# Kernel optimization log

Measured on AMD Instinct MI355X. Metric: run time of the kernel, lower is better.

Reference implementation:

```python
"""One hybrid decoder layer with three parallel causal token-mixer branches.

The branches are a short gated convolution, forgetting attention and memory
cross-attention. They are merged by per-channel sigmoid gates and followed by
a squared-ReLU MLP.

Inputs:
  x   (BATCH, SEQ, D_MODEL)          residual stream
  mem (BATCH, MEM_TOKENS, D_MODEL)   fixed memory tokens
  plus the learned parameters built in setup_inputs().
Output: (BATCH, SEQ, D_MODEL)
"""
import math
import jax, jax.numpy as jnp
from jax import lax

D_MODEL = 2048
BATCH = 2
SEQ = 4096
DEPTH = 1

EPS = 1e-6
BLOCK_Q = 128
CONV_WIDTH = D_MODEL // 2
CONV_TAPS = 3
FOX_HEAD_DIM = 128
FOX_HEADS = (D_MODEL // 2) // FOX_HEAD_DIM
FOX_WIDTH = FOX_HEADS * FOX_HEAD_DIM
MEM_TOKENS = 256
MEM_HEADS = 4
MEM_HEAD_DIM = (D_MODEL // 2) // MEM_HEADS
MEM_WIDTH = MEM_HEADS * MEM_HEAD_DIM
N_BRANCHES = 3
D_FF = 4 * D_MODEL
IN_COLS = 3 * CONV_WIDTH + 3 * FOX_WIDTH + FOX_HEADS + MEM_WIDTH + N_BRANCHES * D_MODEL


def _rms(x, g):
    xf = x.astype(jnp.float32)
    y = xf * lax.rsqrt(jnp.mean(xf * xf, axis=-1, keepdims=True) + EPS)
    return (y * g.astype(jnp.float32)).astype(x.dtype)


def _causal_dwconv(u, w):
    s = u.shape[1]
    up = jnp.pad(u, ((0, 0), (CONV_TAPS - 1, 0), (0, 0)))
    y = w[0] * up[:, 0:s]
    for i in range(1, CONV_TAPS):
        y = y + w[i] * up[:, i:i + s]
    return y


def _forgetting_attention(q, k, v, log_f):
    b, s, h, d = q.shape
    nb = s // BLOCK_Q
    c = jnp.cumsum(log_f, axis=1).transpose(0, 2, 1)
    qh = q.transpose(0, 2, 1, 3)
    kh = k.transpose(0, 2, 1, 3)
    vh = v.transpose(0, 2, 1, 3)
    q_blocks = qh.reshape(b, h, nb, BLOCK_Q, d).transpose(2, 0, 1, 3, 4)
    c_blocks = c.reshape(b, h, nb, BLOCK_Q).transpose(2, 0, 1, 3)
    pos_blocks = jnp.arange(s).reshape(nb, BLOCK_Q)
    kpos = jnp.arange(s)
    scale = 1.0 / math.sqrt(d)

    def one_block(args):
        qb, cb, pb = args
        logits = jnp.einsum('bhqd,bhkd->bhqk', qb, kh,
                            preferred_element_type=jnp.float32) * scale
        logits = logits + (cb[..., None] - c[:, :, None, :])
        logits = jnp.where(pb[:, None] >= kpos[None, :], logits, -jnp.inf)
        p = jax.nn.softmax(logits, axis=-1)
        return jnp.einsum('bhqk,bhkd->bhqd', p.astype(vh.dtype), vh)

    out = lax.map(one_block, (q_blocks, c_blocks, pos_blocks))
    return out.transpose(1, 0, 3, 2, 4).reshape(b, s, h * d)


def _memory_attention(qm, mem, mem_norm_g, w_mem_kv, mem_q_g, mem_k_g):
    b, s, _, _ = qm.shape
    m = mem.shape[1]
    kv = _rms(mem, mem_norm_g) @ w_mem_kv
    km = kv[..., :MEM_WIDTH].reshape(b, m, MEM_HEADS, MEM_HEAD_DIM)
    vm = kv[..., MEM_WIDTH:].reshape(b, m, MEM_HEADS, MEM_HEAD_DIM)
    qm = _rms(qm, mem_q_g)
    km = _rms(km, mem_k_g)
    logits = jnp.einsum('bshd,bmhd->bhsm', qm, km,
                        preferred_element_type=jnp.float32) / math.sqrt(MEM_HEAD_DIM)
    p = jax.nn.softmax(logits, axis=-1)
    out = jnp.einsum('bhsm,bmhd->bshd', p.astype(vm.dtype), vm)
    return out.reshape(b, s, MEM_WIDTH)


def setup_inputs(seed: int = 0) -> dict:
    key = jax.random.key(seed)
    ks = jax.random.split(key, 20)
    f32 = jnp.float32

    def nrm(k, shape, fan_in):
        return jax.random.normal(k, shape, f32) * (fan_in ** -0.5)

    def gain(k, n):
        return 1.0 + 0.02 * jax.random.normal(k, (n,), f32)

    return {
        "x": jax.random.normal(ks[0], (BATCH, SEQ, D_MODEL), f32),
        "mem": jax.random.normal(ks[1], (BATCH, MEM_TOKENS, D_MODEL), f32),
        "norm1_g": gain(ks[2], D_MODEL),
        "w_in": nrm(ks[3], (D_MODEL, IN_COLS), D_MODEL),
        "b_f": jax.random.uniform(ks[4], (FOX_HEADS,), f32, minval=1.0, maxval=4.0),
        "conv_w": nrm(ks[5], (CONV_TAPS, CONV_WIDTH), CONV_TAPS),
        "fox_q_g": gain(ks[6], FOX_HEAD_DIM),
        "fox_k_g": gain(ks[7], FOX_HEAD_DIM),
        "mem_norm_g": gain(ks[8], D_MODEL),
        "w_mem_kv": nrm(ks[9], (D_MODEL, 2 * MEM_WIDTH), D_MODEL),
        "mem_q_g": gain(ks[10], MEM_HEAD_DIM),
        "mem_k_g": gain(ks[11], MEM_HEAD_DIM),
        "w_conv_out": nrm(ks[12], (CONV_WIDTH, D_MODEL), CONV_WIDTH),
        "w_fox_out": nrm(ks[13], (FOX_WIDTH, D_MODEL), FOX_WIDTH),
        "w_mem_out": nrm(ks[14], (MEM_WIDTH, D_MODEL), MEM_WIDTH),
        "w_out": nrm(ks[15], (D_MODEL, D_MODEL), D_MODEL),
        "norm2_g": gain(ks[16], D_MODEL),
        "w_up": nrm(ks[17], (D_MODEL, D_FF), D_MODEL),
        "w_down": nrm(ks[18], (D_FF, D_MODEL), D_FF),
    }


def reference(x, mem, norm1_g, w_in, b_f, conv_w, fox_q_g, fox_k_g, mem_norm_g,
              w_mem_kv, mem_q_g, mem_k_g, w_conv_out, w_fox_out, w_mem_out,
              w_out, norm2_g, w_up, w_down):
    b, s, _ = x.shape
    for _layer in range(DEPTH):
        h = _rms(x, norm1_g)
        proj = h @ w_in
        o = 0
        conv_bg = proj[..., o:o + CONV_WIDTH]; o += CONV_WIDTH
        conv_cg = proj[..., o:o + CONV_WIDTH]; o += CONV_WIDTH
        conv_v = proj[..., o:o + CONV_WIDTH]; o += CONV_WIDTH
        fq = proj[..., o:o + FOX_WIDTH]; o += FOX_WIDTH
        fk = proj[..., o:o + FOX_WIDTH]; o += FOX_WIDTH
        fv = proj[..., o:o + FOX_WIDTH]; o += FOX_WIDTH
        f_logit = proj[..., o:o + FOX_HEADS]; o += FOX_HEADS
        mq = proj[..., o:o + MEM_WIDTH]; o += MEM_WIDTH
        gate_logit = proj[..., o:o + N_BRANCHES * D_MODEL]

        y_conv = conv_bg * _causal_dwconv(conv_cg * conv_v, conv_w)
        o_conv = y_conv @ w_conv_out

        fq = _rms(fq.reshape(b, s, FOX_HEADS, FOX_HEAD_DIM), fox_q_g)
        fk = _rms(fk.reshape(b, s, FOX_HEADS, FOX_HEAD_DIM), fox_k_g)
        fv = fv.reshape(b, s, FOX_HEADS, FOX_HEAD_DIM)
        log_f = jax.nn.log_sigmoid(f_logit.astype(jnp.float32) + b_f.astype(jnp.float32))
        o_fox = _forgetting_attention(fq, fk, fv, log_f) @ w_fox_out

        mq = mq.reshape(b, s, MEM_HEADS, MEM_HEAD_DIM)
        o_mem = _memory_attention(mq, mem, mem_norm_g, w_mem_kv, mem_q_g, mem_k_g) @ w_mem_out

        g = jax.nn.sigmoid(gate_logit).reshape(b, s, N_BRANCHES, D_MODEL)
        merged = g[:, :, 0] * o_conv + g[:, :, 1] * o_fox + g[:, :, 2] * o_mem
        x = x + merged @ w_out

        h2 = _rms(x, norm2_g)
        x = x + jnp.square(jax.nn.relu(h2 @ w_up)) @ w_down
    return x
```

## Files before the change

### kernel.hip

```cpp
#include <hip/hip_runtime.h>
#include <hip/hip_bf16.h>
#include <cstdio>
#include <cstdint>

typedef unsigned short bf16_t;
typedef short bf16x8 __attribute__((ext_vector_type(8)));
typedef float f32x4 __attribute__((ext_vector_type(4)));
typedef float f32x16 __attribute__((ext_vector_type(16)));
typedef unsigned u32x4 __attribute__((ext_vector_type(4)));
typedef unsigned u32x2 __attribute__((ext_vector_type(2)));

constexpr int BATCH = 2, SEQ = 4096, DM = 2048, M = BATCH * SEQ;
constexpr int CW = 1024, FH = 8, FD = 128, MT = 256, MH = 4, MD = 256, DFF = 8192;
constexpr int IN_COLS = 13320, OC_FL = 6144;
constexpr int NPACK = 13312;
constexpr int PJ = 7168;
constexpr int PC_BG = 0, PC_CG = 1024, PC_V = 2048, PC_FQ = 3072, PC_FK = 4096, PC_FV = 5120, PC_MQ = 6144;
constexpr int NG = 6144;
constexpr float EPS = 1e-6f;
constexpr float LOG2E = 1.4426950408889634f;
constexpr float C2F = 0.08838834764831845f * LOG2E;
constexpr float C2M = 0.0625f * LOG2E;

constexpr size_t MiB = 1u << 20;
constexpr size_t WS_CTL = 0;
constexpr size_t WS_WIN = 1 * MiB;
constexpr size_t WS_WC = 61 * MiB;
constexpr size_t WS_WOUT = 73 * MiB;
constexpr size_t WS_WUP = 81 * MiB;
constexpr size_t WS_WDN = 113 * MiB;
constexpr size_t WS_HB = 145 * MiB;
constexpr size_t WS_PROJ = 179 * MiB;
constexpr size_t WS_GATES = 291 * MiB;
constexpr size_t WS_KV = 387 * MiB;
constexpr size_t WS_VMT = 389 * MiB;
constexpr size_t WS_PM = 390 * MiB;
constexpr size_t WS_LF = 406 * MiB;
constexpr size_t WS_NCK = WS_LF + 256 * 1024;
constexpr size_t WS_RV = WS_LF + 512 * 1024;
constexpr size_t WS_SSP = 407 * MiB;
constexpr size_t WS_END = 408 * MiB;
constexpr size_t WS_MERGED = WS_WIN;
constexpr size_t WS_U = WS_PROJ;
constexpr size_t WS_X1B = WS_HB;

__device__ __forceinline__ float bf2f(bf16_t v) { return __uint_as_float(((unsigned)v) << 16); }
__device__ __forceinline__ bf16_t f2bf(float f) { unsigned u = __float_as_uint(f); return (bf16_t)((u + 0x7fffu + ((u >> 16) & 1u)) >> 16); }
__device__ __forceinline__ unsigned pk2(float lo, float hi) { return (unsigned)f2bf(lo) | ((unsigned)f2bf(hi) << 16); }
__device__ __forceinline__ float wave_sum(float v) {
#pragma unroll
    for (int o = 1; o < 64; o <<= 1) v += __shfl_xor(v, o);
    return v;
}
__device__ __forceinline__ float wave_max(float v) {
#pragma unroll
    for (int o = 1; o < 64; o <<= 1) v = fmaxf(v, __shfl_xor(v, o));
    return v;
}
__device__ __forceinline__ void unpack8(u32x4 w, float* v) {
    v[0] = __uint_as_float(w.x << 16); v[1] = __uint_as_float(w.x & 0xffff0000u);
    v[2] = __uint_as_float(w.y << 16); v[3] = __uint_as_float(w.y & 0xffff0000u);
    v[4] = __uint_as_float(w.z << 16); v[5] = __uint_as_float(w.z & 0xffff0000u);
    v[6] = __uint_as_float(w.w << 16); v[7] = __uint_as_float(w.w & 0xffff0000u);
}
__device__ __forceinline__ u32x4 pack8f(const float* v) { u32x4 w; w.x = pk2(v[0], v[1]); w.y = pk2(v[2], v[3]); w.z = pk2(v[4], v[5]); w.w = pk2(v[6], v[7]); return w; }

__device__ __forceinline__ void elem_scan(int bh, int tid, const float* __restrict__ lf, float* __restrict__ nck, __attribute__((address_space(3))) float* xs) {
    const int b = bh >> 3, h = bh & 7, lane = tid & 63, wave = tid >> 6;
    const float* src = lf + ((size_t)b * SEQ + 8 * tid) * 8 + h;
    float v[8];
#pragma unroll
    for (int e = 0; e < 8; ++e) v[e] = src[e * 8];
    float s = 0.f;
#pragma unroll
    for (int e = 0; e < 8; ++e) { s += v[e]; v[e] = s; }
    float incl = s;
#pragma unroll
    for (int o = 1; o < 64; o <<= 1) { const float n = __shfl_up(incl, o); if (lane >= o) incl += n; }
    if (lane == 63) xs[wave] = incl;
    __syncthreads();
    float off = incl - s;
    for (int w = 0; w < wave; ++w) off += xs[w];
    f32x4 o0, o1;
#pragma unroll
    for (int e = 0; e < 4; ++e) { o0[e] = -(off + v[e]) * LOG2E; o1[e] = -(off + v[4 + e]) * LOG2E; }
    float* dst = nck + (size_t)bh * SEQ + 8 * tid;
    *(f32x4*)dst = o0; *(f32x4*)(dst + 4) = o1;
}

namespace pg8 {
#define PG8_LAS __attribute__((address_space(3)))
constexpr int BM = 256, BK = 64, HALF = 128, HTB = HALF * BK * 2, STAGE_BYTES = 8 * HTB, NXCD = 8, WGM = 4;
__host__ __device__ __forceinline__ int lds_byte(int r, int c) { const int st = (r >> 4) * 2 + (c >> 5), rr = r & 15, cc = c & 31, ob = rr * 64 + cc * 2; return st * 1024 + (ob ^ (((ob >> 9) & 1) << 5)); }
__host__ __device__ __forceinline__ void stage_rc(int b, int& R, int& C) { const int st = b / 1024, sb = b % 1024, swz = sb ^ (((sb >> 9) & 1) << 5); R = (st >> 1) * 16 + swz / 64; C = (st & 1) * 32 + (swz % 64) / 2; }
__host__ __device__ __forceinline__ int perm32(int rho) { const int n = rho >> 4, i = rho & 15; return 8 * (i >> 2) + 4 * n + (i & 3); }
struct Unit { unsigned A, B; int pm, pn, seg; };
typedef __amdgpu_buffer_rsrc_t Rsrc;
__device__ __forceinline__ void tile_of(int L, int nM, int nN, int& pm, int& pn) {
    const int nwg = nM * nN; int wgid = L;
    { const int q = nwg / NXCD, r = nwg % NXCD, xcd = wgid % NXCD, off = wgid / NXCD; wgid = (xcd < r ? xcd * (q + 1) : r * (q + 1) + (xcd - r) * q) + off; }
    const int nig = WGM * nN, gid = wgid / nig, fm = gid * WGM, gsz = (nM - fm) < WGM ? (nM - fm) : WGM;
    pm = fm + ((wgid % nig) % gsz); pn = (wgid % nig) / gsz;
}
__device__ __forceinline__ unsigned cvt_pk_bf16(float lo, float hi) { unsigned r; asm volatile("v_cvt_pk_bf16_f32 %0, %1, %2" : "=v"(r) : "v"(lo), "v"(hi)); return r; }
template <class Epi, class Sched, bool ALIGN_EPI = true, bool SP2 = true, bool PEEL = false>
__device__ __forceinline__ void gemm_phase(unsigned char* wsb, PG8_LAS unsigned char* lds, const int lda, const int ldb, const int K, const Sched& S, const Epi& E) {
    int tid_ = threadIdx.x; asm volatile("" : "+v"(tid_));
    asm volatile("" : "+s"(wsb));
    const Rsrc rs = __builtin_amdgcn_make_buffer_rsrc((void*)wsb, 0, -1, 0x00020000);
    const int tid = tid_, wid = __builtin_amdgcn_readfirstlane(tid >> 6), lane = tid & 63, wr = wid >> 2, wc = wid & 3, fr = lane & 15, fq = lane >> 4;
    const int nt = K / BK;
    unsigned voffA[2], voffB[2];
#pragma unroll
    for (int i = 0; i < 2; ++i) { int R, C; stage_rc(tid * 16 + i * 8192, R, C); const int Rb = (R & ~31) + perm32(R & 31);
        voffA[i] = (unsigned)(R * lda + C) * 2u; voffB[i] = (unsigned)(Rb * ldb + C) * 2u; }
    const unsigned kstep = (unsigned)(BK * 2);
    const unsigned hstepA = (unsigned)HALF * lda * 2, hstepB = (unsigned)HALF * ldb * 2;
    const unsigned ldsw = (unsigned)wid * 1024u;
    const int aoff = lds_byte(wr * 64 + fr, fq * 8), boff = lds_byte(wc * 32 + fr, fq * 8);
#define PG8_SA(b, h) (((b) * 2 + (h)) * HTB)
#define PG8_SB(b, h) ((4 + (b) * 2 + (h)) * HTB)
#define PG8_STAGE(bufoff, soff, voff) do { _Pragma("unroll") for (int _i = 0; _i < 2; ++_i) \
        __builtin_amdgcn_raw_ptr_buffer_load_lds(rs, (PG8_LAS void*)(lds + (bufoff) + ldsw + _i * 8192), 16, (int)(voff)[_i], (int)(soff), 0, 0); } while (0)
#define PG8_LDA(dst, b, h) do { _Pragma("unroll") for (int m = 0; m < 4; ++m) _Pragma("unroll") for (int k = 0; k < 2; ++k) dst[m][k] = *(const PG8_LAS bf16x8*)(lds + PG8_SA(b, h) + aoff + m * 2048 + k * 1024); } while (0)
#define PG8_LDB(dst, b, h) do { _Pragma("unroll") for (int n = 0; n < 2; ++n) _Pragma("unroll") for (int k = 0; k < 2; ++k) dst[n][k] = *(const PG8_LAS bf16x8*)(lds + PG8_SB(b, h) + boff + n * 2048 + k * 1024); } while (0)
#define PG8_MMA(ai, bj, At, Bt) do { __builtin_amdgcn_s_setprio(1); _Pragma("unroll") for (int m = 0; m < 4; ++m) _Pragma("unroll") for (int n = 0; n < 2; ++n) _Pragma("unroll") for (int k = 0; k < 2; ++k) \
        acc[ai][bj][m][n] = __builtin_amdgcn_mfma_f32_16x16x32_bf16(Bt[n][k], At[m][k], acc[ai][bj][m][n], 0, 0, 0); __builtin_amdgcn_s_setprio(0); } while (0)
#define PG8_WAIT_V(n) asm volatile("s_waitcnt vmcnt(" #n ")" ::: "memory")
#define PG8_WAIT_L(n) asm volatile("s_waitcnt lgkmcnt(" #n ")" ::: "memory")
#define PG8_BAR __builtin_amdgcn_s_barrier()
#define PG8_SCHED __builtin_amdgcn_sched_barrier(0)
    Unit cur, nxt; int ui = 0;
    if (!S.next(0, cur)) return;
    f32x4 acc[2][2][4][2];
#pragma unroll
    for (int a = 0; a < 2; ++a)
#pragma unroll
        for (int b = 0; b < 2; ++b)
#pragma unroll
            for (int m = 0; m < 4; ++m)
#pragma unroll
                for (int n = 0; n < 2; ++n) acc[a][b][m][n] = (f32x4){0.f, 0.f, 0.f, 0.f};
    bf16x8 At[4][2], B0[2][2], B1[2][2];
    unsigned cA = cur.A, cB = cur.B;
    if constexpr (SP2) {
        PG8_STAGE(PG8_SB(0, 0), cB, voffB); PG8_STAGE(PG8_SB(0, 1), cB + hstepB, voffB); PG8_STAGE(PG8_SA(0, 0), cA, voffA); PG8_STAGE(PG8_SA(0, 1), cA + hstepA, voffA);
        PG8_STAGE(PG8_SB(1, 0), cB + kstep, voffB); PG8_STAGE(PG8_SA(1, 0), cA + kstep, voffA); PG8_STAGE(PG8_SB(1, 1), cB + hstepB + kstep, voffB);
        if (wr == 1) PG8_BAR;
        PG8_WAIT_V(8); PG8_BAR;
        PG8_WAIT_V(6); PG8_BAR;
    } else {
        PG8_STAGE(PG8_SB(0, 0), cB, voffB); PG8_STAGE(PG8_SA(0, 0), cA, voffA); PG8_STAGE(PG8_SB(0, 1), cB + hstepB, voffB); PG8_STAGE(PG8_SA(0, 1), cA + hstepA, voffA);
        if (wr == 1) PG8_BAR;
        PG8_WAIT_V(4); PG8_BAR;
        PG8_STAGE(PG8_SB(1, 0), cB + kstep, voffB); PG8_STAGE(PG8_SA(1, 0), cA + kstep, voffA); PG8_STAGE(PG8_SB(1, 1), cB + hstepB + kstep, voffB);
        PG8_WAIT_V(6); PG8_BAR;
    }
    for (;;) {
        const bool has_next = S.next(ui + 1, nxt);
        const unsigned nA = has_next ? nxt.A : cA, nB = has_next ? nxt.B : cB;
#define PG8_TRIP(t, W) do { \
            const bool last = ((t) == nt - 2); \
            const unsigned a1 = cA + (unsigned)((t) + 1) * kstep; \
            const unsigned a2 = last ? nA : cA + (unsigned)((t) + 2) * kstep, b2 = last ? nB : cB + (unsigned)((t) + 2) * kstep; \
            const unsigned a3 = a2 + kstep, b3 = b2 + kstep; \
            PG8_LDB(B0, 0, 0); PG8_LDB(B1, 0, 1); PG8_SCHED; PG8_LDA(At, 0, 0); PG8_STAGE(PG8_SA(1, 1), a1 + hstepA, voffA); \
            PG8_WAIT_V(W); PG8_WAIT_L(0); PG8_BAR; PG8_MMA(0, 0, At, B0); PG8_MMA(0, 1, At, B1); PG8_BAR; PG8_SCHED; \
            PG8_LDA(At, 0, 1); PG8_STAGE(PG8_SB(0, 0), b2, voffB); PG8_STAGE(PG8_SB(0, 1), b2 + hstepB, voffB); PG8_STAGE(PG8_SA(0, 0), a2, voffA); \
            PG8_WAIT_V(W); PG8_WAIT_L(0); PG8_BAR; PG8_MMA(1, 0, At, B0); PG8_MMA(1, 1, At, B1); PG8_BAR; PG8_SCHED; \
            PG8_LDB(B0, 1, 0); PG8_LDB(B1, 1, 1); PG8_SCHED; PG8_LDA(At, 1, 0); PG8_STAGE(PG8_SA(0, 1), a2 + hstepA, voffA); \
            PG8_WAIT_V(8); PG8_WAIT_L(0); PG8_BAR; PG8_MMA(0, 0, At, B0); PG8_MMA(0, 1, At, B1); PG8_BAR; PG8_SCHED; \
            PG8_LDA(At, 1, 1); PG8_STAGE(PG8_SB(1, 0), b3, voffB); PG8_STAGE(PG8_SB(1, 1), b3 + hstepB, voffB); PG8_STAGE(PG8_SA(1, 0), a3, voffA); \
            PG8_WAIT_V(8); PG8_WAIT_L(0); PG8_BAR; PG8_MMA(1, 0, At, B0); PG8_MMA(1, 1, At, B1); PG8_BAR; PG8_SCHED; } while (0)
        static_assert(SP2, "this build keeps only the two-MFMA-blocks-per-barrier-pair schedule");
        int t0 = 0;
        if constexpr (PEEL) { if (ui > 0) { PG8_TRIP(0, 24); t0 = 2; } }
        for (int t = t0; t < nt; t += 2) PG8_TRIP(t, 8);
#undef PG8_TRIP
        if constexpr (ALIGN_EPI) { if (wr == 0) PG8_BAR; }
        E(acc, cur, wr, wc, fr, fq, lds);
        if (!has_next) break;
#pragma unroll
        for (int a = 0; a < 2; ++a)
#pragma unroll
            for (int b = 0; b < 2; ++b)
#pragma unroll
                for (int m = 0; m < 4; ++m)
#pragma unroll
                    for (int n = 0; n < 2; ++n) acc[a][b][m][n] = (f32x4){0.f, 0.f, 0.f, 0.f};
        cur = nxt; cA = nA; cB = nB; ++ui;
        if constexpr (ALIGN_EPI) { if (wr == 1) PG8_BAR; }
    }
    PG8_WAIT_V(0);
    if constexpr (!ALIGN_EPI) { if (wr == 0) PG8_BAR; }
    PG8_BAR;
#undef PG8_SA
#undef PG8_SB
#undef PG8_STAGE
#undef PG8_LDA
#undef PG8_LDB
#undef PG8_MMA
#undef PG8_WAIT_V
#undef PG8_WAIT_L
#undef PG8_BAR
#undef PG8_SCHED
}
typedef f32x4 Acc[2][2][4][2];
constexpr int XCH_OFF = 131072 + 1024;

struct EpiP1 { bf16_t* proj; bf16_t* gates; bf16_t* kv; bf16_t* vmT; const float* fqg; const float* fkg; const float* mqg; const float* mkg; const float* conv_w;
    __device__ __forceinline__ void operator()(Acc& acc, const Unit& u, int wr, int wc, int fr, int fq, PG8_LAS unsigned char* lds) const {
        asm volatile("" : "+v"(fr), "+v"(fq));
        bf16_t* base; int ldc; int kind = 0; int colt = u.pn * BM;
        if (u.seg == 1) { base = kv; ldc = 2048; kind = 3; }
        else if (u.seg == 2) { base = vmT + (size_t)u.pn * (MD * MT); ldc = MT; colt = 0; }
        else if (u.pn < PJ / BM) { base = proj; ldc = PJ; kind = u.seg >= 4 ? u.seg : ((u.pn >= PC_FQ / BM && u.pn < PC_FV / BM) ? 2 : (u.pn >= PC_MQ / BM ? 3 : 0)); }
        else { base = gates; ldc = NG; colt -= PJ; kind = 1; }
        const int row0 = u.pm + wr * 64 + fr, col0 = colt + wc * 32 + 8 * fq;
        if (kind == 4) {
#pragma unroll
            for (int ai = 0; ai < 2; ++ai) { u32x4 Cq[4][2];
#pragma unroll
                for (int m = 0; m < 4; ++m)
#pragma unroll
                    for (int bj = 0; bj < 2; ++bj) Cq[m][bj] = *(const u32x4*)((const char*)base + (unsigned)((row0 + ai * HALF + m * 16) * PJ + col0 + bj * HALF - (PC_V - PC_CG)) * 2u);
#pragma unroll
                for (int m = 0; m < 4; ++m)
#pragma unroll
                    for (int bj = 0; bj < 2; ++bj) { float g[8]; unpack8(Cq[m][bj], g);
                        f32x4 v0 = acc[ai][bj][m][0], v1 = acc[ai][bj][m][1];
#pragma unroll
                        for (int e = 0; e < 4; ++e) { v0[e] *= g[e]; v1[e] *= g[4 + e]; }
                        u32x4 w; w.x = cvt_pk_bf16(v0[0], v0[1]); w.y = cvt_pk_bf16(v0[2], v0[3]); w.z = cvt_pk_bf16(v1[0], v1[1]); w.w = cvt_pk_bf16(v1[2], v1[3]);
                        *(u32x4*)((char*)base + (unsigned)((row0 + ai * HALF + m * 16) * PJ + col0 + bj * HALF) * 2u) = w; }
                asm volatile("" ::: "memory"); }
            return;
        }
        if (kind == 5) {
            const bool first = (u.pm & (SEQ - 1)) == 0;
#pragma unroll
            for (int bj = 0; bj < 2; ++bj) { const int ch = col0 + bj * HALF;
                const f32x4 k0a = *(const f32x4*)(conv_w + ch), k0b = *(const f32x4*)(conv_w + ch + 4), k1a = *(const f32x4*)(conv_w + CW + ch), k1b = *(const f32x4*)(conv_w + CW + ch + 4),
                            k2a = *(const f32x4*)(conv_w + 2 * CW + ch), k2b = *(const f32x4*)(conv_w + 2 * CW + ch + 4);
#pragma unroll
                for (int ai = 0; ai < 2; ++ai) { u32x4 Uq[4][3];
#pragma unroll
                    for (int m = 0; m < 4; ++m) { const int row = row0 + ai * HALF + m * 16; const unsigned o0 = (unsigned)(row * PJ + PC_V + ch) * 2u;
                        Uq[m][0] = *(const u32x4*)((const char*)base + o0); Uq[m][1] = *(const u32x4*)((const char*)base + (row >= 1 ? o0 - 2u * PJ : o0)); Uq[m][2] = *(const u32x4*)((const char*)base + (row >= 2 ? o0 - 4u * PJ : o0)); }
#pragma unroll
                    for (int m = 0; m < 4; ++m) { const int row = row0 + ai * HALF + m * 16, t = row & (SEQ - 1), lr = ai * HALF + wr * 64 + m * 16 + fr;
                        const u32x4 Z = {0u, 0u, 0u, 0u};
                        float a0[8], a1[8], a2[8]; unpack8(Uq[m][0], a0); unpack8(t >= 1 ? Uq[m][1] : Z, a1); unpack8(t >= 2 ? Uq[m][2] : Z, a2);
                        f32x4 v0 = acc[ai][bj][m][0], v1 = acc[ai][bj][m][1];
#pragma unroll
                        for (int e = 0; e < 4; ++e) { v0[e] *= k2a[e] * a0[e] + k1a[e] * a1[e] + k0a[e] * a2[e]; v1[e] *= k2b[e] * a0[4 + e] + k1b[e] * a1[4 + e] + k0b[e] * a2[4 + e]; }
                        u32x4 w; w.x = cvt_pk_bf16(v0[0], v0[1]); w.y = cvt_pk_bf16(v0[2], v0[3]); w.z = cvt_pk_bf16(v1[0], v1[1]); w.w = cvt_pk_bf16(v1[2], v1[3]);
                        if (first || lr >= 2) *(u32x4*)((char*)base + (unsigned)(row * PJ + ch) * 2u) = w; }
                    asm volatile("" ::: "memory"); } }
            return;
        }
        if (kind >= 2) {
            PG8_LAS float* X = (PG8_LAS float*)(lds + XCH_OFF);
#pragma unroll
            for (int ai = 0; ai < 2; ++ai)
#pragma unroll
                for (int m = 0; m < 4; ++m)
#pragma unroll
                    for (int bj = 0; bj < 2; ++bj) { const f32x4 v0 = acc[ai][bj][m][0], v1 = acc[ai][bj][m][1];
                        float s = (v0[0] * v0[0] + v0[1] * v0[1]) + (v0[2] * v0[2] + v0[3] * v0[3]) + (v1[0] * v1[0] + v1[1] * v1[1]) + (v1[2] * v1[2] + v1[3] * v1[3]);
                        s += __shfl_xor(s, 16); s += __shfl_xor(s, 32);
                        if (fq == 0) X[((ai * HALF + wr * 64 + m * 16 + fr) * 2 + bj) * 4 + wc] = s; }
            asm volatile("s_waitcnt lgkmcnt(0)" ::: "memory"); __builtin_amdgcn_s_barrier(); asm volatile("" ::: "memory");
            const bool isq = u.pn < PC_FK / BM;
            const float inv = kind == 3 ? (1.f / MD) : (1.f / FD);
            f32x4 g[2][2];
            if (kind == 3) { const float* gp = u.seg == 1 ? mkg : mqg; const float sc = u.seg == 1 ? 1.f : C2M;
#pragma unroll
                for (int bj = 0; bj < 2; ++bj) { const int gi = bj * HALF + wc * 32 + 8 * fq; g[bj][0] = *(const f32x4*)(gp + gi) * sc; g[bj][1] = *(const f32x4*)(gp + gi + 4) * sc; }
            } else if (isq) {
                const int gi = wc * 32 + 8 * fq; g[0][0] = *(const f32x4*)(fqg + gi) * C2F; g[0][1] = *(const f32x4*)(fqg + gi + 4) * C2F; g[1][0] = g[0][0]; g[1][1] = g[0][1];
            } else {
                const int gi = wc * 32 + 8 * fq; g[0][0] = *(const f32x4*)(fkg + gi); g[0][1] = *(const f32x4*)(fkg + gi + 4); g[1][0] = g[0][0]; g[1][1] = g[0][1];
            }
#pragma unroll
            for (int ai = 0; ai < 2; ++ai)
#pragma unroll
                for (int m = 0; m < 4; ++m) { const int rl = ai * HALF + wr * 64 + m * 16 + fr;
                    const f32x4 t0 = *(PG8_LAS const f32x4*)(X + rl * 8), t1 = *(PG8_LAS const f32x4*)(X + rl * 8 + 4);
                    float s0 = (t0[0] + t0[1]) + (t0[2] + t0[3]), s1 = (t1[0] + t1[1]) + (t1[2] + t1[3]);
                    if (kind == 3) { s0 += s1; s1 = s0; }
                    const float r0 = rsqrtf(s0 * inv + EPS), r1 = rsqrtf(s1 * inv + EPS);
                    bf16_t* rowp = base + (size_t)(row0 + ai * HALF + m * 16) * ldc + col0;
#pragma unroll
                    for (int bj = 0; bj < 2; ++bj) { const float r = bj ? r1 : r0; const f32x4 v0 = acc[ai][bj][m][0] * g[bj][0] * r, v1 = acc[ai][bj][m][1] * g[bj][1] * r;
                        u32x4 w; w.x = cvt_pk_bf16(v0[0], v0[1]); w.y = cvt_pk_bf16(v0[2], v0[3]); w.z = cvt_pk_bf16(v1[0], v1[1]); w.w = cvt_pk_bf16(v1[2], v1[3]);
                        *(u32x4*)(rowp + bj * HALF) = w; } }
            return;
        }
        const bool sig = kind == 1;
#pragma unroll
        for (int ai = 0; ai < 2; ++ai)
#pragma unroll
            for (int m = 0; m < 4; ++m) { bf16_t* rowp = base + (size_t)(row0 + ai * HALF + m * 16) * ldc + col0;
#pragma unroll
                for (int bj = 0; bj < 2; ++bj) { f32x4 v0 = acc[ai][bj][m][0], v1 = acc[ai][bj][m][1];
                    if (sig) {
#pragma unroll
                        for (int e = 0; e < 4; ++e) { v0[e] = __builtin_amdgcn_rcpf(1.f + __builtin_amdgcn_exp2f(-LOG2E * v0[e])); v1[e] = __builtin_amdgcn_rcpf(1.f + __builtin_amdgcn_exp2f(-LOG2E * v1[e])); } }
                    u32x4 w; w.x = cvt_pk_bf16(v0[0], v0[1]); w.y = cvt_pk_bf16(v0[2], v0[3]); w.z = cvt_pk_bf16(v1[0], v1[1]); w.w = cvt_pk_bf16(v1[2], v1[3]);
                    *(u32x4*)(rowp + bj * HALF) = w; } }
    } };
constexpr int P1_NTRI = BATCH * 17 * 4, P1_NPOOL = (M / BM) * ((NPACK - 3 * CW) / BM) + 16, P1_NUNITS = 3 * P1_NTRI + P1_NPOOL;
struct SchedP1 { unsigned hb, W; int G, c;
    __device__ __forceinline__ bool next(int i, Unit& u) const {
        constexpr int nM = M / BM, nN = (NPACK - 3 * CW) / BM, NMAIN = nM * nN;
        int p;
        if (i < 3) {
            if (c < P1_NTRI) { const int j = c & 3, q = c >> 2, b = q / 17, ti = q - 17 * b;
                u.pm = b * SEQ + (ti < 16 ? 254 * ti : SEQ - BM); u.pn = (i == 0 ? 4 : (i == 1 ? 8 : 0)) + j; u.seg = i == 0 ? 0 : 3 + i;
                u.A = hb + (unsigned)u.pm * DM * 2; u.B = W + (unsigned)u.pn * BM * DM * 2; return true; }
            p = i * (G - P1_NTRI) + (c - P1_NTRI);
        } else p = 3 * (G - P1_NTRI) + (i - 3) * G + c;
        if (p >= 16 + NMAIN) return false;
        if (p >= 16) { int pm, pn; tile_of(p - 16, nM, nN, pm, pn); u.pm = pm * BM; u.pn = pn + 3 * CW / BM; u.seg = 0; u.A = hb + (unsigned)u.pm * DM * 2; u.B = W + (unsigned)u.pn * BM * DM * 2; return true; }
        const int r = p;
        const int b = r >> 3, hm = r & 3;
        if ((r & 4) == 0) { u.seg = 1; u.pm = b * MT; u.pn = hm; u.A = hb + (unsigned)(M + b * MT) * DM * 2; u.B = W + (unsigned)(NPACK + hm * MD) * DM * 2; }
        else { u.seg = 2; u.pm = 0; u.pn = b * MH + hm; u.A = W + (unsigned)(NPACK + MH * MD + hm * MD) * DM * 2; u.B = hb + (unsigned)(M + b * MT) * DM * 2; }
        return true; } };

struct EpiP3 { const bf16_t* gates; bf16_t* tmp; bf16_t* merged;
    __device__ __forceinline__ void operator()(Acc& acc, const Unit& u, int wr, int wc, int fr, int fq, PG8_LAS unsigned char*) const {
        asm volatile("" : "+v"(fr), "+v"(fq));
        const int row0 = u.pm * BM + wr * 64 + fr, col0 = u.pn * BM + wc * 32 + 8 * fq;
#pragma unroll
        for (int ai = 0; ai < 2; ++ai) { u32x4 Gq[4][2], Tq[4][2];
#pragma unroll
            for (int m = 0; m < 4; ++m)
#pragma unroll
                for (int bj = 0; bj < 2; ++bj) { const size_t row = (size_t)(row0 + ai * HALF + m * 16); const int col = col0 + bj * HALF;
                    Gq[m][bj] = *(const u32x4*)(gates + row * NG + u.seg * DM + col); if (u.seg > 0) Tq[m][bj] = *(const u32x4*)(tmp + row * DM + col); }
#pragma unroll
            for (int m = 0; m < 4; ++m)
#pragma unroll
                for (int bj = 0; bj < 2; ++bj) { const size_t row = (size_t)(row0 + ai * HALF + m * 16); const int col = col0 + bj * HALF;
                    float g[8]; unpack8(Gq[m][bj], g);
                    f32x4 v0 = acc[ai][bj][m][0], v1 = acc[ai][bj][m][1];
#pragma unroll
                    for (int e = 0; e < 4; ++e) { v0[e] *= g[e]; v1[e] *= g[4 + e]; }
                    if (u.seg > 0) { float t[8]; unpack8(Tq[m][bj], t);
#pragma unroll
                        for (int e = 0; e < 4; ++e) { v0[e] += t[e]; v1[e] += t[4 + e]; } }
                    u32x4 w; w.x = cvt_pk_bf16(v0[0], v0[1]); w.y = cvt_pk_bf16(v0[2], v0[3]); w.z = cvt_pk_bf16(v1[0], v1[1]); w.w = cvt_pk_bf16(v1[2], v1[3]);
                    if (u.seg < 2) *(u32x4*)(tmp + row * DM + col) = w; else *(u32x4*)(merged + row * DM + col) = w; }
            asm volatile("" ::: "memory"); }
    } };
struct SchedP3 { unsigned proj, Wc; int G, c;
    __device__ __forceinline__ bool next(int i, Unit& u) const {
        const int ti = i / 2, seg = 1 + (i - 2 * ti), L = ti * G + c; constexpr int nM = M / BM, nN = DM / BM;
        if (L >= nM * nN) return false;
        tile_of(L, nM, nN, u.pm, u.pn); u.seg = seg;
        const int acol = seg == 0 ? PC_BG : (seg == 1 ? PC_FQ : PC_MQ);
        u.A = proj + ((unsigned)u.pm * BM * PJ + acol) * 2; u.B = Wc + ((unsigned)seg * DM * 1024 + (unsigned)u.pn * BM * 1024) * 2; return true; } };

struct SchedG { unsigned A, B; int lda, ldb, nM, nN, G, c;
    __device__ __forceinline__ bool next(int i, Unit& u) const {
        const int L = i * G + c; if (L >= nM * nN) return false;
        tile_of(L, nM, nN, u.pm, u.pn); u.seg = 0; u.A = A + (unsigned)u.pm * BM * lda * 2; u.B = B + (unsigned)u.pn * BM * ldb * 2; return true; } };

struct EpiP4 { const float* rv; bf16_t* x1b; float* ssp;
    __device__ __forceinline__ void operator()(Acc& acc, const Unit& u, int wr, int wc, int fr, int fq, PG8_LAS unsigned char*) const {
        asm volatile("" : "+v"(fr), "+v"(fq));
        const int row0 = u.pm * BM + wr * 64 + fr, col0 = u.pn * BM + wc * 32 + 8 * fq;
#pragma unroll
        for (int ai = 0; ai < 2; ++ai) { u32x4 Hq[4][2]; float rr[4];
#pragma unroll
            for (int m = 0; m < 4; ++m) { const size_t row = (size_t)(row0 + ai * HALF + m * 16); rr[m] = rv[row];
#pragma unroll
                for (int bj = 0; bj < 2; ++bj) Hq[m][bj] = *(const u32x4*)(x1b + row * DM + col0 + bj * HALF); }
#pragma unroll
            for (int m = 0; m < 4; ++m) { const size_t row = (size_t)(row0 + ai * HALF + m * 16); float s = 0.f;
#pragma unroll
                for (int bj = 0; bj < 2; ++bj) { float h[8]; unpack8(Hq[m][bj], h);
                    f32x4 v0 = acc[ai][bj][m][0], v1 = acc[ai][bj][m][1];
#pragma unroll
                    for (int e = 0; e < 4; ++e) { v0[e] += h[e] * rr[m]; v1[e] += h[4 + e] * rr[m]; }
                    u32x4 w; w.x = cvt_pk_bf16(v0[0], v0[1]); w.y = cvt_pk_bf16(v0[2], v0[3]); w.z = cvt_pk_bf16(v1[0], v1[1]); w.w = cvt_pk_bf16(v1[2], v1[3]);
                    *(u32x4*)(x1b + row * DM + col0 + bj * HALF) = w;
                    s += (v0[0] * v0[0] + v0[1] * v0[1]) + (v0[2] * v0[2] + v0[3] * v0[3]) + (v1[0] * v1[0] + v1[1] * v1[1]) + (v1[2] * v1[2] + v1[3] * v1[3]); }
                s += __shfl_xor(s, 16); s += __shfl_xor(s, 32);
                if (fq == 0) ssp[row * 32 + u.pn * 4 + wc] = s; }
            asm volatile("" ::: "memory"); }
    } };
struct EpiP5 { const float* ssp; bf16_t* U;
    __device__ __forceinline__ void operator()(Acc& acc, const Unit& u, int wr, int wc, int fr, int fq, PG8_LAS unsigned char*) const {
        const int row0 = u.pm * BM + wr * 64 + fr, col0 = u.pn * BM + wc * 32 + 8 * fq;
#pragma unroll
        for (int ai = 0; ai < 2; ++ai)
#pragma unroll
            for (int m = 0; m < 4; ++m) { const size_t row = (size_t)(row0 + ai * HALF + m * 16);
                const f32x4 p0 = *(const f32x4*)(ssp + row * 32 + fq * 8), p1 = *(const f32x4*)(ssp + row * 32 + fq * 8 + 4);
                float s = (p0[0] + p0[1]) + (p0[2] + p0[3]) + (p1[0] + p1[1]) + (p1[2] + p1[3]);
                s += __shfl_xor(s, 16); s += __shfl_xor(s, 32);
                const float r = rsqrtf(s * (1.f / DM) + EPS);
#pragma unroll
                for (int bj = 0; bj < 2; ++bj) { f32x4 v0 = acc[ai][bj][m][0] * r, v1 = acc[ai][bj][m][1] * r;
#pragma unroll
                    for (int e = 0; e < 4; ++e) { v0[e] = fmaxf(v0[e], 0.f); v0[e] *= v0[e]; v1[e] = fmaxf(v1[e], 0.f); v1[e] *= v1[e]; }
                    u32x4 w; w.x = cvt_pk_bf16(v0[0], v0[1]); w.y = cvt_pk_bf16(v0[2], v0[3]); w.z = cvt_pk_bf16(v1[0], v1[1]); w.w = cvt_pk_bf16(v1[2], v1[3]);
                    *(u32x4*)(U + row * DFF + col0 + bj * HALF) = w; } }
    } };
struct EpiP6 { float* out; const bf16_t* x1b;
    __device__ __forceinline__ void operator()(Acc& acc, const Unit& u, int wr, int wc, int fr, int fq, PG8_LAS unsigned char*) const {
        asm volatile("" : "+v"(fr), "+v"(fq));
        const int row0 = u.pm * BM + wr * 64 + fr, col0 = u.pn * BM + wc * 32 + 8 * fq;
#pragma unroll
        for (int ai = 0; ai < 2; ++ai) { u32x4 Tq[4][2];
#pragma unroll
            for (int m = 0; m < 4; ++m)
#pragma unroll
                for (int bj = 0; bj < 2; ++bj) Tq[m][bj] = *(const u32x4*)(x1b + (size_t)(row0 + ai * HALF + m * 16) * DM + col0 + bj * HALF);
#pragma unroll
            for (int m = 0; m < 4; ++m)
#pragma unroll
                for (int bj = 0; bj < 2; ++bj) { const size_t off = (size_t)(row0 + ai * HALF + m * 16) * DM + col0 + bj * HALF;
                    float t[8]; unpack8(Tq[m][bj], t);
                    f32x4 v0 = acc[ai][bj][m][0], v1 = acc[ai][bj][m][1];
#pragma unroll
                    for (int e = 0; e < 4; ++e) { v0[e] += t[e]; v1[e] += t[4 + e]; }
                    *(f32x4*)(out + off) = v0; *(f32x4*)(out + off + 4) = v1; }
            asm volatile("" ::: "memory"); }
    } };
struct EpiMemS { bf16_t* PM;
    __device__ __forceinline__ void operator()(Acc& acc, const Unit& u, int wr, int wc, int fr, int fq, PG8_LAS unsigned char* lds) const {
        PG8_LAS float* X1 = (PG8_LAS float*)(lds + XCH_OFF); PG8_LAS float* X2 = X1 + 1024;
#pragma unroll
        for (int ai = 0; ai < 2; ++ai)
#pragma unroll
            for (int m = 0; m < 4; ++m) { float v = -INFINITY;
#pragma unroll
                for (int bj = 0; bj < 2; ++bj)
#pragma unroll
                    for (int n = 0; n < 2; ++n)
#pragma unroll
                        for (int e = 0; e < 4; ++e) v = fmaxf(v, acc[ai][bj][m][n][e]);
                v = fmaxf(v, __shfl_xor(v, 16)); v = fmaxf(v, __shfl_xor(v, 32));
                if (fq == 0) X1[(ai * HALF + wr * 64 + m * 16 + fr) * 4 + wc] = v; }
        asm volatile("s_waitcnt lgkmcnt(0)" ::: "memory"); __builtin_amdgcn_s_barrier(); asm volatile("" ::: "memory");
#pragma unroll
        for (int ai = 0; ai < 2; ++ai)
#pragma unroll
            for (int m = 0; m < 4; ++m) { const int rl = ai * HALF + wr * 64 + m * 16 + fr;
                const f32x4 t = *(PG8_LAS const f32x4*)(X1 + rl * 4); const float mx = fmaxf(fmaxf(t[0], t[1]), fmaxf(t[2], t[3]));
                float s = 0.f;
#pragma unroll
                for (int bj = 0; bj < 2; ++bj)
#pragma unroll
                    for (int n = 0; n < 2; ++n)
#pragma unroll
                        for (int e = 0; e < 4; ++e) { const float p = __builtin_amdgcn_exp2f(acc[ai][bj][m][n][e] - mx); acc[ai][bj][m][n][e] = p; s += p; }
                s += __shfl_xor(s, 16); s += __shfl_xor(s, 32);
                if (fq == 0) X2[rl * 4 + wc] = s; }
        asm volatile("s_waitcnt lgkmcnt(0)" ::: "memory"); __builtin_amdgcn_s_barrier(); asm volatile("" ::: "memory");
        const int row0 = u.pm * BM, col0 = u.seg * MT + wc * 32 + 8 * fq;
#pragma unroll
        for (int ai = 0; ai < 2; ++ai)
#pragma unroll
            for (int m = 0; m < 4; ++m) { const int rl = ai * HALF + wr * 64 + m * 16 + fr;
                const f32x4 t = *(PG8_LAS const f32x4*)(X2 + rl * 4); const float r = 1.f / ((t[0] + t[1]) + (t[2] + t[3]));
#pragma unroll
                for (int bj = 0; bj < 2; ++bj) { const f32x4 v0 = acc[ai][bj][m][0] * r, v1 = acc[ai][bj][m][1] * r;
                    u32x4 w; w.x = cvt_pk_bf16(v0[0], v0[1]); w.y = cvt_pk_bf16(v0[2], v0[3]); w.z = cvt_pk_bf16(v1[0], v1[1]); w.w = cvt_pk_bf16(v1[2], v1[3]);
                    *(u32x4*)(PM + (size_t)(row0 + rl) * 1024 + col0 + bj * HALF) = w; } }
    } };
struct EpiPlain { bf16_t* base; int ldc;
    __device__ __forceinline__ void operator()(Acc& acc, const Unit& u, int wr, int wc, int fr, int fq, PG8_LAS unsigned char*) const {
        const int row0 = u.pm * BM + wr * 64 + fr, col0 = u.pn * BM + wc * 32 + 8 * fq;
#pragma unroll
        for (int ai = 0; ai < 2; ++ai)
#pragma unroll
            for (int m = 0; m < 4; ++m) { bf16_t* rowp = base + (size_t)(row0 + ai * HALF + m * 16) * ldc + col0;
#pragma unroll
                for (int bj = 0; bj < 2; ++bj) { const f32x4 v0 = acc[ai][bj][m][0], v1 = acc[ai][bj][m][1];
                    u32x4 w; w.x = cvt_pk_bf16(v0[0], v0[1]); w.y = cvt_pk_bf16(v0[2], v0[3]); w.z = cvt_pk_bf16(v1[0], v1[1]); w.w = cvt_pk_bf16(v1[2], v1[3]);
                    *(u32x4*)(rowp + bj * HALF) = w; } }
    } };
struct SchedOne { Unit u; __device__ __forceinline__ bool next(int i, Unit& o) const { if (i) return false; o = u; return true; } };
}


namespace fox {
#define FLAS __attribute__((address_space(3)))
constexpr int NW = 8, QBLK = 32, KVBLK = 64, QB = NW * QBLK, D = 128;
constexpr int SHM_V = KVBLK * D * 2, SHM_K = KVBLK * D * 2;
constexpr int OFF_V = 0, OFF_K = 2 * SHM_V, OFF_WS = OFF_K + 2 * SHM_K, OFF_C = OFF_WS + NW * 64 * 4, LDS_NEED = OFF_C + SEQ * 4;
constexpr float THR2 = 8.f * LOG2E;
#define KSWZ(row, colB) ((row) * 256 + ((colB) ^ (((row) & 7) << 4)))
#define SBAR() __builtin_amdgcn_sched_barrier(0)
__device__ __forceinline__ int v_st(int k, int c) { const int kk = (k & ~0xC) | ((k & 4) << 1) | ((k & 8) >> 1); return ((kk >> 3) * 4 + (c >> 5)) * 512 + ((kk & 7) * 32 + (c & 31)) * 2; }
__device__ __forceinline__ int v_rd_base(int lane) { return ((lane & 3) << 3) | (((lane >> 2) & 3) << 6) | (((lane >> 4) & 1) << 5) | (((lane >> 5) & 1) << 8); }
constexpr int v_rd_off(int d0, int ks, int half) { return d0 * 512 + ks * 4096 + half * 2048; }
__device__ __forceinline__ int crow(int r, int hi) { return (r & 3) + 8 * (r >> 2) + 4 * hi; }
__device__ __forceinline__ unsigned cvtpk(float lo, float hi) { unsigned r; asm volatile("v_cvt_pk_bf16_f32 %0, %1, %2" : "=v"(r) : "v"(lo), "v"(hi)); return r; }
typedef short s16x4 __attribute__((ext_vector_type(4)));
__device__ __forceinline__ void mask_tile(f32x16& p0, f32x16& p1, int dq) {
    const float NEG = -__builtin_inff();
#pragma unroll
    for (int r = 0; r < 16; ++r) { const int c = (r & 3) + 8 * (r >> 2); if (dq - c < 0) p0[r] = NEG; if (dq - c - 32 < 0) p1[r] = NEG; }
}
__device__ __forceinline__ void partialSM(f32x16& p0, f32x16& p1, float& m_reg, float& mn, float& alpha) {
    float pmax = p0[0];
#pragma unroll
    for (int r = 1; r < 16; ++r) pmax = fmaxf(pmax, p0[r]);
#pragma unroll
    for (int r = 0; r < 16; ++r) pmax = fmaxf(pmax, p1[r]);
    { auto rr = __builtin_amdgcn_permlane32_swap(__float_as_uint(pmax), __float_as_uint(pmax), false, false);
      pmax = fmaxf(__uint_as_float(rr[0]), __uint_as_float(rr[1])); }
    if (__builtin_expect(__all((pmax - m_reg) <= THR2), 1)) { mn = m_reg; alpha = 1.f; }
    else { mn = fmaxf(m_reg, pmax); alpha = __builtin_amdgcn_exp2f(m_reg - mn); m_reg = mn; }
#pragma unroll
    for (int r = 0; r < 16; ++r) p0[r] = p0[r] - mn;
#pragma unroll
    for (int r = 0; r < 16; ++r) p1[r] = p1[r] - mn;
#pragma unroll
    for (int r = 0; r < 16; ++r) p0[r] = __builtin_amdgcn_exp2f(p0[r]);
}
__device__ __forceinline__ void finishSM(f32x16& p0, f32x16& p1, float alpha, float& l_reg, bf16x8& pa0, bf16x8& pa1, bf16x8& pa2, bf16x8& pa3) {
#pragma unroll
    for (int r = 0; r < 16; ++r) p1[r] = __builtin_amdgcn_exp2f(p1[r]);
    float ps = 0;
#pragma unroll
    for (int r = 0; r < 16; ++r) ps += p0[r];
#pragma unroll
    for (int r = 0; r < 16; ++r) ps += p1[r];
    { auto rr = __builtin_amdgcn_permlane32_swap(__float_as_uint(ps), __float_as_uint(ps), false, false);
      ps = __uint_as_float(rr[0]) + __uint_as_float(rr[1]); }
    l_reg = l_reg * alpha + ps;
#define PK4(P, B_, OUT) do { unsigned a0 = cvtpk(P[B_+0], P[B_+1]), a1 = cvtpk(P[B_+2], P[B_+3]);                          \
        unsigned b0 = cvtpk(P[B_+4], P[B_+5]), b1 = cvtpk(P[B_+6], P[B_+7]);                                             \
        auto r0 = __builtin_amdgcn_permlane32_swap(a0, b0, false, false); auto r1 = __builtin_amdgcn_permlane32_swap(a1, b1, false, false); \
        u32x4 w = {r0[0], r1[0], r0[1], r1[1]}; OUT = __builtin_bit_cast(bf16x8, w); } while (0)
    PK4(p0, 0, pa0); PK4(p0, 8, pa1); PK4(p1, 0, pa2); PK4(p1, 8, pa3);
#undef PK4
}
template <int KB>
__device__ __forceinline__ void qkt(f32x16& p0, f32x16& p1, FLAS const char* K_lds, FLAS const float* ctile, int r32, int hi, const bf16x8* qr) {
    FLAS const float* cl = ctile + 4 * hi;
#pragma unroll
    for (int g = 0; g < 4; ++g) { const f32x4 a = *(FLAS const f32x4*)(cl + 8 * g), b = *(FLAS const f32x4*)(cl + 32 + 8 * g);
#pragma unroll
        for (int e = 0; e < 4; ++e) { p0[4 * g + e] = a[e]; p1[4 * g + e] = b[e]; } }
    FLAS const char* kb[4];
#pragma unroll
    for (int dd = 0; dd < 4; ++dd) kb[dd] = K_lds + KB * SHM_K + KSWZ(r32, (dd * 16 + hi * 8) * 2);
#pragma unroll
    for (int d0 = 0; d0 < 8; ++d0) { FLAS const char* a = kb[d0 & 3] + (d0 >> 2) * 128;
        const bf16x8 b0 = *(FLAS const bf16x8*)(a);
        const bf16x8 b1 = *(FLAS const bf16x8*)(a + 32 * 256);
        p0 = __builtin_amdgcn_mfma_f32_32x32x16_bf16(b0, qr[d0], p0, 0, 0, 0);
        p1 = __builtin_amdgcn_mfma_f32_32x32x16_bf16(b1, qr[d0], p1, 0, 0, 0); }
}
template <int VB>
__device__ __forceinline__ void pv_tile(f32x16* o, int vb0, bf16x8 pa0, bf16x8 pa1, bf16x8 pa2, bf16x8 pa3) {
#define TRRD(dst, off) asm volatile("ds_read_b64_tr_b16 %0, %1 offset:%2" : "=&v"(dst) : "v"(vb0), "i"(off) : "memory")
#define PV_D0(d0) do { s16x4 l0, l1, l2, l3, h0, h1, h2, h3; constexpr int b_ = OFF_V + VB * SHM_V + v_rd_off(d0, 0, 0); \
        TRRD(l0, b_); TRRD(h0, b_ + 2048); TRRD(l1, b_ + 4096); TRRD(h1, b_ + 6144); TRRD(l2, b_ + 8192); TRRD(h2, b_ + 10240); TRRD(l3, b_ + 12288); TRRD(h3, b_ + 14336); \
        asm volatile("s_waitcnt lgkmcnt(0)" ::: "memory"); SBAR();   \
        o[d0] = __builtin_amdgcn_mfma_f32_32x32x16_bf16(pa0, (bf16x8){l0[0], l0[1], l0[2], l0[3], h0[0], h0[1], h0[2], h0[3]}, o[d0], 0, 0, 0);   \
        o[d0] = __builtin_amdgcn_mfma_f32_32x32x16_bf16(pa1, (bf16x8){l1[0], l1[1], l1[2], l1[3], h1[0], h1[1], h1[2], h1[3]}, o[d0], 0, 0, 0);   \
        o[d0] = __builtin_amdgcn_mfma_f32_32x32x16_bf16(pa2, (bf16x8){l2[0], l2[1], l2[2], l2[3], h2[0], h2[1], h2[2], h2[3]}, o[d0], 0, 0, 0);   \
        o[d0] = __builtin_amdgcn_mfma_f32_32x32x16_bf16(pa3, (bf16x8){l3[0], l3[1], l3[2], l3[3], h3[0], h3[1], h3[2], h3[3]}, o[d0], 0, 0, 0); } while (0)
    PV_D0(0); PV_D0(1); PV_D0(2); PV_D0(3);
#undef PV_D0
#undef TRRD
}
struct BlockRef { bf16_t* base; int P0; };
struct Seam { bf16x8 qr[8]; bf16x8 st_v0, st_v1, st_k0, st_k1; };
#define VMW() asm volatile("s_waitcnt vmcnt(0)" ::: "memory")
#define VMWN(n) asm volatile("s_waitcnt vmcnt(%0)" :: "i"(n) : "memory")
#define LD8(p) (*(const bf16x8*)(p))
#define FRESH(t_) int t_ = threadIdx.x; asm volatile("" : "+v"(t_))
#define SLOAD_H(Bp, k0) do { FRESH(t_); const unsigned toff_ = (unsigned)((t_ >> 4) * PJ + (t_ & 15) * 8); const bf16_t* tk_ = (Bp) + PC_FK + (size_t)(k0) * PJ; const bf16_t* tv_ = (Bp) + PC_FV + (size_t)(k0) * PJ; \
        S.st_v0 = LD8(tv_ + toff_); S.st_v1 = LD8(tv_ + 32 * PJ + toff_); S.st_k0 = LD8(tk_ + toff_); S.st_k1 = LD8(tk_ + 32 * PJ + toff_); } while (0)
#define SWRITE_HK(bf) do { FRESH(t_); const int kws_ = KSWZ(t_ >> 4, (t_ & 15) * 16); *(FLAS bf16x8*)(K_lds + (bf) * SHM_K + kws_) = S.st_k0; *(FLAS bf16x8*)(K_lds + (bf) * SHM_K + kws_ + 32 * 256) = S.st_k1; } while (0)
#define SWRITE_HV(bf) do { FRESH(t_); const int vst0_ = v_st(t_ >> 4, (t_ & 15) * 8), vst1_ = v_st(32 + (t_ >> 4), (t_ & 15) * 8); *(FLAS bf16x8*)(V_lds + (bf) * SHM_V + vst0_) = S.st_v0; *(FLAS bf16x8*)(V_lds + (bf) * SHM_V + vst1_) = S.st_v1; } while (0)
#define SWRITE_H(bf) do { SWRITE_HV(bf); SWRITE_HK(bf); } while (0)
__device__ __forceinline__ int prime(const BlockRef& cur, const float* nck, const float* fqg, const float* fkg, FLAS char* lds, Seam& S) {
    int tid_ = threadIdx.x; asm volatile("" : "+v"(tid_));
    const int tid = tid_, wid = __builtin_amdgcn_readfirstlane(tid >> 6), lane = tid & 63, r32 = lane & 31, hi = lane >> 5;
    FLAS char* K_lds = lds + OFF_K; FLAS float* C_lds = (FLAS float*)(lds + OFF_C);
    const unsigned qoff = (unsigned)(r32 * PJ + hi * 8);
    { const f32x4 c0 = *(const f32x4*)(nck + 4 * tid), c1 = *(const f32x4*)(nck + 2048 + 4 * tid); *(FLAS f32x4*)(C_lds + 4 * tid) = c0; *(FLAS f32x4*)(C_lds + 2048 + 4 * tid) = c1; }
#pragma unroll
    for (int d0 = 0; d0 < 8; ++d0) S.qr[d0] = LD8(cur.base + PC_FQ + (size_t)(cur.P0 + wid * QBLK) * PJ + d0 * 16 + qoff);
    __syncthreads();
    const float gq = fmaxf(fabsf(fqg[lane]), fabsf(fqg[lane + 64])), gk = fmaxf(fabsf(fkg[lane]), fabsf(fkg[lane + 64]));
    const float thresh = 2.f * (1.02f * C2F * FD * wave_max(gq) * wave_max(gk)) + 40.f;
    const float cP0 = C_lds[cur.P0], ct = C_lds[64 * lane + 63];
    const int j_lo = __builtin_amdgcn_readfirstlane(__popcll(__ballot(cP0 - ct > thresh)));
    SLOAD_H(cur.base, j_lo * KVBLK); VMW(); SWRITE_HK(0);
    __syncthreads();
    return j_lo;
}
__device__ __forceinline__ void block(const BlockRef& cur, const int j_lo, FLAS char* lds, Seam& S) {
    int tid_ = threadIdx.x; asm volatile("" : "+v"(tid_));
    const int tid = tid_, wid = __builtin_amdgcn_readfirstlane(tid >> 6), lane = tid & 63, r32 = lane & 31, hi = lane >> 5;
    const int NT = cur.P0 / KVBLK + 4 - j_lo;
    const int qlo = cur.P0 + wid * QBLK;
    FLAS char* V_lds = lds + OFF_V; FLAS char* K_lds = lds + OFF_K; FLAS float* C_lds = (FLAS float*)(lds + OFF_C);
    FLAS float* ws = (FLAS float*)(lds + OFF_WS) + wid * 64; FLAS float* li_l = ws; FLAS float* al_l = ws + 32;
    float m_reg = -1e30f, l_reg = 0; f32x16 o[4] = {};
    const bf16_t* Bh = cur.base;
#define RESC(a) do { if (__any((a) < 1.f)) { if (hi == 0) al_l[r32] = (a); asm volatile("s_waitcnt lgkmcnt(0)" ::: "memory");              \
                     _Pragma("unroll") for (int d_ = 0; d_ < 4; ++d_) _Pragma("unroll") for (int r = 0; r < 16; ++r) o[d_][r] *= al_l[crow(r, hi)]; } } while (0)
#define KBASE(t) ((j_lo + (t)) * KVBLK)
#define MASKT(P0_, P1_, t) do { const int kb_ = KBASE(t); if (kb_ + KVBLK - 1 > qlo) { FRESH(tm_); mask_tile(P0_, P1_, qlo + (tm_ & 31) - 4 * ((tm_ >> 5) & 1) - kb_); } } while (0)
#define VB0() ({ FRESH(tv_); (int)(uintptr_t)lds + v_rd_base(tv_ & 63); })
    f32x16 pA0, pA1, pB0, pB1; float mnA, mnB, alA, alB; bf16x8 pa0, pa1, pa2, pa3;
    SWRITE_HV(0); SBAR();
    if (NT > 1) { SLOAD_H(Bh, KBASE(1)); }
    SBAR(); qkt<0>(pA0, pA1, K_lds, C_lds + KBASE(0), r32, hi, S.qr);
    MASKT(pA0, pA1, 0); partialSM(pA0, pA1, m_reg, mnA, alA);
    if (NT > 1) { VMW(); SWRITE_H(1); }
    __syncthreads();
#define HALF_STEP(PX0, PX1, mnX, alX, PY0, PY1, alY, t, KB, VB, SB) do {                                                      \
        SBAR(); qkt<KB>(PX0, PX1, K_lds, C_lds + KBASE(t), r32, hi, S.qr);                                                    \
        finishSM(PY0, PY1, alY, l_reg, pa0, pa1, pa2, pa3); SBAR();                                                           \
        if ((t) + 1 < NT) { SLOAD_H(Bh, KBASE((t) + 1)); SBAR(); }                                                            \
        pv_tile<VB>(o, VB0(), pa0, pa1, pa2, pa3); MASKT(PX0, PX1, (t)); partialSM(PX0, PX1, m_reg, mnX, alX);                   \
        __syncthreads();                                                                                                      \
        if ((t) + 1 < NT) { VMW(); SWRITE_H(SB); }                                                                            \
        RESC(alX); __syncthreads(); } while (0)
    for (int t = 1; t + 1 < NT; t += 2) {
        HALF_STEP(pB0, pB1, mnB, alB, pA0, pA1, alA, t, 1, 0, 0);
        HALF_STEP(pA0, pA1, mnA, alA, pB0, pB1, alB, t + 1, 0, 1, 1);
    }
    const bool even = (NT & 1) == 0;
    if (even) { SBAR(); qkt<1>(pB0, pB1, K_lds, C_lds + KBASE(NT - 1), r32, hi, S.qr); SBAR(); }
    finishSM(pA0, pA1, alA, l_reg, pa0, pa1, pa2, pa3); SBAR();
    pv_tile<0>(o, VB0(), pa0, pa1, pa2, pa3);
    if (even) { MASKT(pB0, pB1, NT - 1); partialSM(pB0, pB1, m_reg, mnB, alB); __syncthreads(); RESC(alB);
        finishSM(pB0, pB1, alB, l_reg, pa0, pa1, pa2, pa3); SBAR(); pv_tile<1>(o, VB0(), pa0, pa1, pa2, pa3); }
    if (hi == 0) li_l[r32] = l_reg; asm volatile("s_waitcnt lgkmcnt(0)" ::: "memory");
    float rli[16];
#pragma unroll
    for (int r = 0; r < 16; ++r) rli[r] = __builtin_amdgcn_rcpf(li_l[crow(r, hi)]);
    bf16_t* Ow = cur.base + PC_FQ + (size_t)(cur.P0 + wid * QBLK) * PJ;
#pragma unroll
    for (int r = 0; r < 16; ++r) { const int orow = crow(r, hi);
#pragma unroll
        for (int d0 = 0; d0 < 4; ++d0) { const float v = o[d0][r] * rli[r];
            const float vn = __shfl_xor(v, 1);
            if ((r32 & 1) == 0) *(unsigned*)(Ow + (unsigned)(orow * PJ + d0 * 32 + r32)) = cvtpk(v, vn); } }
    __syncthreads();
#undef RESC
#undef KBASE
#undef MASKT
#undef VB0
#undef HALF_STEP
}
#undef VMW
#undef VMWN
#undef LD8
#undef SLOAD_H
#undef SWRITE_HK
#undef SWRITE_HV
#undef SWRITE_H
#undef FRESH
#undef SBAR
#undef KSWZ
__device__ __forceinline__ void phase_item(FLAS char* lds, bf16_t* proj, const float* nck, const float* fqg, const float* fkg, int bh, int qb) {
    Seam S;
    const BlockRef cur{proj + (size_t)(bh >> 3) * SEQ * PJ + (bh & 7) * FD, qb * QB};
    const int j_lo = prime(cur, nck + (size_t)bh * SEQ, fqg, fkg, lds, S);
    block(cur, j_lo, lds, S);
}
}

constexpr int NWAVES = 8, LDS_BYTES = 147456, RING_BYTES = 131072, MISC_OFF = RING_BYTES + 320;
#define GAS __attribute__((address_space(1)))
#define LAS __attribute__((address_space(3)))
#define XB_TMO      128
#define XB_XCNT(j)  (256  + 64 * (j))
#define XB_XSUB(j)  (1280 + 64 * (j))
#define XB_XGEN(j)  (2304 + 64 * (j))
#define XB_TOP      3328
#define XB_TOPGEN   3392
#define XCD_BAR_WORDS 3456
#define XB_SPIN_CAP (1u << 18)
__device__ __forceinline__ unsigned xb_ld(unsigned* p)              { return __hip_atomic_load(p, __ATOMIC_RELAXED, __HIP_MEMORY_SCOPE_AGENT); }
__device__ __forceinline__ unsigned xb_add(unsigned* p, unsigned v) { return __hip_atomic_fetch_add(p, v, __ATOMIC_RELAXED, __HIP_MEMORY_SCOPE_AGENT); }
__device__ __forceinline__ unsigned xb_xcc_id() { return (unsigned)__builtin_amdgcn_s_getreg((3 << 11) | 20) & 0xFu; }
#define XB_SPIN(cond, bar) do { unsigned _sp = 0; while (cond) { __builtin_amdgcn_s_sleep(1); \
    if ((++_sp & 255u) == 0u) { if (xb_ld(&(bar)[XB_TMO])) break; if (_sp > XB_SPIN_CAP) { atomicAdd(&(bar)[XB_TMO], 1u); break; } } } } while (0)
struct XcdBarrier { unsigned* bar; unsigned x; volatile LAS unsigned* st; };
__device__ __forceinline__ XcdBarrier xcd_barrier_post(unsigned* bar, volatile LAS unsigned* st) {
    XcdBarrier b; b.bar = bar; b.x = xb_xcc_id(); b.st = st;
    if (threadIdx.x == 0) (void)xb_add(&bar[XB_XCNT(b.x)], 1u);
    return b;
}
__device__ __forceinline__ void xcd_barrier_complete(unsigned* bar, unsigned x, unsigned& nloc, unsigned& nx) {
    const unsigned G = gridDim.x * gridDim.y * gridDim.z;
    unsigned sum, cnt, mine, sp = 0u;
    for (;;) {
        sum = 0u; cnt = 0u; mine = 0u;
#pragma unroll
        for (unsigned j = 0; j < 16; ++j) { const unsigned c = xb_ld(&bar[XB_XCNT(j)]); sum += c; cnt += (c > 0u) ? 1u : 0u; mine = (j == x) ? c : mine; }
        if (sum == G) break;
        __builtin_amdgcn_s_sleep(1);
        if ((++sp & 255u) == 0u) { if (xb_ld(&bar[XB_TMO])) break; if (sp > XB_SPIN_CAP) { atomicAdd(&bar[XB_TMO], 1u); break; } }
    }
    nloc = mine > 0u ? mine : 1u; nx = cnt > 0u ? cnt : 1u;
}
__device__ __forceinline__ void xcd_barrier(const XcdBarrier& b) {
    asm volatile("s_waitcnt vmcnt(0)" ::: "memory");
    __syncthreads();
    if (threadIdx.x == 0) {
        unsigned* bar = b.bar;
        __builtin_amdgcn_s_waitcnt(0);
        unsigned nloc = b.st[0], nx = b.st[1];
        if (nloc == 0u) { xcd_barrier_complete(bar, b.x, nloc, nx); b.st[0] = nloc; b.st[1] = nx; }
        const unsigned old = xb_add(&bar[XB_XSUB(b.x)], 1u);
        const unsigned gen = old / nloc;
        if (old + 1u == (gen + 1u) * nloc) {
            __builtin_amdgcn_fence(__ATOMIC_RELEASE, "agent");
            asm volatile("s_waitcnt vmcnt(0)" ::: "memory");
            const unsigned og = xb_add(&bar[XB_TOP], 1u);
            const unsigned tg = og / nx;
            if (og + 1u == (tg + 1u) * nx) xb_add(&bar[XB_TOPGEN], 1u);
            else XB_SPIN(xb_ld(&bar[XB_TOPGEN]) == tg, bar);
            __builtin_amdgcn_fence(__ATOMIC_ACQUIRE, "agent");
            xb_add(&bar[XB_XGEN(b.x)], 1u);
            asm volatile("s_waitcnt vmcnt(0)" ::: "memory");
        } else {
            XB_SPIN(xb_ld(&bar[XB_XGEN(b.x)]) == gen, bar);
            __builtin_amdgcn_fence(__ATOMIC_ACQUIRE, "agent");
            asm volatile("s_waitcnt vmcnt(0)" ::: "memory");
        }
    }
    __syncthreads();
}

struct TrRegs { f32x4 v[16]; };
__device__ __forceinline__ void p0_tr_load(TrRegs& R, const float* __restrict__ W, int ldw, int nblk, int remap, int item, int lane) {
    const int kb = item / nblk, nb = item - kb * nblk, k0 = 64 * kb, n0 = 64 * nb;
    const int src0 = n0 + ((remap && n0 >= OC_FL) ? 8 : 0);
    const int kr = lane >> 4, nc = (lane & 15) * 4;
    const float* wp = W + (size_t)(k0 + 2 * kr) * ldw + src0 + nc;
#pragma unroll
    for (int i = 0; i < 8; ++i) { R.v[2 * i] = __builtin_nontemporal_load((const f32x4*)(wp + (size_t)(8 * i) * ldw)); R.v[2 * i + 1] = __builtin_nontemporal_load((const f32x4*)(wp + (size_t)(8 * i + 1) * ldw)); }
}
__device__ __forceinline__ void p0_tr_store(const TrRegs& R, int K, int nblk, const float* __restrict__ g, bf16_t* __restrict__ WT, int row_off, LAS unsigned* scr, int item, int lane) {
    const int kb = item / nblk, nb = item - kb * nblk, k0 = 64 * kb, n0 = 64 * nb;
    const int kr = lane >> 4, nc = (lane & 15) * 4;
#pragma unroll
    for (int i = 0; i < 8; ++i) {
        float g0 = 1.f, g1 = 1.f; if (g) { g0 = g[k0 + 8 * i + 2 * kr]; g1 = g[k0 + 8 * i + 2 * kr + 1]; }
        const int kp = 4 * i + kr;
#pragma unroll
        for (int e = 0; e < 4; ++e) scr[(nc + e) * 33 + kp] = pk2(R.v[2 * i][e] * g0, R.v[2 * i + 1][e] * g1);
    }
    asm volatile("s_waitcnt lgkmcnt(0)" ::: "memory");
    const int cch = lane & 7;
#pragma unroll
    for (int j = 0; j < 8; ++j) { const int n = (lane >> 3) + 8 * j; const LAS unsigned* s = scr + n * 33 + 4 * cch;
        u32x4 o; o.x = s[0]; o.y = s[1]; o.z = s[2]; o.w = s[3];
        *(u32x4*)(WT + (size_t)(row_off + n0 + n) * K + k0 + 8 * cch) = o; }
    asm volatile("s_waitcnt lgkmcnt(0)" ::: "memory");
}
__device__ __forceinline__ void p0_transpose_item(const float* __restrict__ W, int ldw, int K, int nblk, const float* __restrict__ g, bf16_t* __restrict__ WT, int row_off, int remap, LAS unsigned* scr, int item, int lane) {
    TrRegs R; p0_tr_load(R, W, ldw, nblk, remap, item, lane); p0_tr_store(R, K, nblk, g, WT, row_off, scr, item, lane);
}
struct RowRegs { f32x4 v[8]; };
__device__ __forceinline__ void p0_row_load(RowRegs& R, int row, int lane, const float* __restrict__ x, const float* __restrict__ mem) {
    const float* src = row < M ? x + (size_t)row * DM : mem + (size_t)(row - M) * DM;
#pragma unroll
    for (int j = 0; j < 8; ++j) R.v[j] = __builtin_nontemporal_load((const f32x4*)(src + 256 * j + 4 * lane));
}
__device__ __forceinline__ void p0_row_proc(const RowRegs& R, int row, int lane, const float* __restrict__ b_f, bf16_t* __restrict__ hb, float* __restrict__ lf, float* __restrict__ rv, const LAS float* wfs) {
    const bool is_x = row < M;
    float ss = 0.f;
#pragma unroll
    for (int j = 0; j < 8; ++j) ss += R.v[j].x * R.v[j].x + R.v[j].y * R.v[j].y + R.v[j].z * R.v[j].z + R.v[j].w * R.v[j].w;
    ss = wave_sum(ss);
    const float r = rsqrtf(ss * (1.f / DM) + EPS);
    if (is_x && lane == 0) rv[row] = sqrtf(ss * (1.f / DM) + EPS);
    bf16_t* dst = hb + (size_t)row * DM;
#pragma unroll
    for (int j = 0; j < 8; ++j) { u32x2 w; w.x = pk2(R.v[j].x * r, R.v[j].y * r); w.y = pk2(R.v[j].z * r, R.v[j].w * r); *(u32x2*)(dst + 256 * j + 4 * lane) = w; }
    if (is_x) {
        float a[8] = {0.f, 0.f, 0.f, 0.f, 0.f, 0.f, 0.f, 0.f};
#pragma unroll
        for (int j = 0; j < 8; ++j)
#pragma unroll
            for (int e = 0; e < 4; ++e) {
                const float xv = R.v[j][e];
                const f32x4 w0 = *(const LAS f32x4*)(wfs + ((((j * 4 + e) * 2 + 0) * 64 + lane) * 4));
                const f32x4 w1 = *(const LAS f32x4*)(wfs + ((((j * 4 + e) * 2 + 1) * 64 + lane) * 4));
                a[0] += xv * w0.x; a[1] += xv * w0.y; a[2] += xv * w0.z; a[3] += xv * w0.w;
                a[4] += xv * w1.x; a[5] += xv * w1.y; a[6] += xv * w1.z; a[7] += xv * w1.w;
            }
#pragma unroll
        for (int cc = 0; cc < 8; ++cc) a[cc] = wave_sum(a[cc]);
        if (lane < 8) {
            float z = 0.f;
#pragma unroll
            for (int cc = 0; cc < 8; ++cc) z = (lane == cc) ? a[cc] : z;
            z = z * r + b_f[lane];
            const float ls = (z >= 0.f) ? -log1pf(expf(-z)) : z - log1pf(expf(z));
            lf[(size_t)row * 8 + lane] = ls;
        }
    }
}

struct Args { const float* in[19]; float* out; unsigned char* ws; int ph_lo, ph_hi; };
constexpr int NPH = 8;
__global__ void __launch_bounds__(NWAVES * 64, 2) mega(Args a) {
    extern __shared__ __attribute__((aligned(16))) unsigned char lds_raw[];
    PG8_LAS unsigned char* lds = (PG8_LAS unsigned char*)lds_raw;
    unsigned char* ws = a.ws;
    const int G = gridDim.x, c = blockIdx.x;
#define FRESH_TID() int tid = threadIdx.x; asm volatile("" : "+v"(tid)); const int lane = tid & 63; const int wave = __builtin_amdgcn_readfirstlane(tid >> 6); (void)lane; (void)wave;
    bf16_t* hb = (bf16_t*)(ws + WS_HB); bf16_t* proj = (bf16_t*)(ws + WS_PROJ); bf16_t* gates = (bf16_t*)(ws + WS_GATES); bf16_t* kv = (bf16_t*)(ws + WS_KV); bf16_t* vmT = (bf16_t*)(ws + WS_VMT); bf16_t* PM = (bf16_t*)(ws + WS_PM);
    float* lf = (float*)(ws + WS_LF); float* nck = (float*)(ws + WS_NCK);
    float* ssp = (float*)(ws + WS_SSP); bf16_t* merged = (bf16_t*)(ws + WS_MERGED); bf16_t* U = (bf16_t*)(ws + WS_U); bf16_t* x1b = (bf16_t*)(ws + WS_X1B);
    volatile LAS unsigned* MISC = (volatile LAS unsigned*)(lds + MISC_OFF);
    if (threadIdx.x < 32) MISC[threadIdx.x] = 0u;
    __syncthreads();
    const bool multi = (a.ph_hi - a.ph_lo) > 1;
    XcdBarrier bar; bar.bar = (unsigned*)(ws + WS_CTL); bar.x = 0; bar.st = nullptr;
    if (multi) bar = xcd_barrier_post((unsigned*)(ws + WS_CTL), MISC + 8);
#define IN(k) (a.ph_lo <= (k) && (k) < a.ph_hi)
#define SEAM(k) do { if (IN(k) && IN((k) + 1)) xcd_barrier(bar); } while (0)
    if (IN(0)) {
        FRESH_TID();
        const float* x = a.in[0]; const float* mem = a.in[1]; const float* g1 = a.in[2]; const float* w_in = a.in[3]; const float* b_f = a.in[4];
        __syncthreads();
        LAS float* wfs = (LAS float*)lds;
        const int gw = c * NWAVES + wave, ngw = G * NWAVES;
        RowRegs cur; int row = gw;
        if (row < M + BATCH * MT) p0_row_load(cur, row, lane, x, mem);
        { f32x4 wa[4], wb[4]; float gg[4];
#pragma unroll
          for (int e = 0; e < 4; ++e) { const int k = 4 * tid + e; const float* p = w_in + (size_t)k * IN_COLS + OC_FL; wa[e] = *(const f32x4*)p; wb[e] = *(const f32x4*)(p + 4); gg[e] = g1[k]; }
          const int j = tid >> 6, l = tid & 63;
#pragma unroll
          for (int e = 0; e < 4; ++e) { *(LAS f32x4*)(wfs + ((((j * 4 + e) * 2 + 0) * 64 + l) * 4)) = wa[e] * gg[e]; *(LAS f32x4*)(wfs + ((((j * 4 + e) * 2 + 1) * 64 + l) * 4)) = wb[e] * gg[e]; } }
        __syncthreads();
        while (row < M + BATCH * MT) {
            RowRegs nxt; const int nrow = row + ngw;
            if (nrow < M + BATCH * MT) p0_row_load(nxt, nrow, lane, x, mem);
            p0_row_proc(cur, row, lane, b_f, hb, lf, (float*)(ws + WS_RV), wfs);
            cur = nxt; row = nrow;
        }
        __syncthreads();
        LAS unsigned* scr = (LAS unsigned*)(lds + wave * 8448);
        bf16_t* WinT = (bf16_t*)(ws + WS_WIN);
        constexpr int I_IN = (DM / 64) * (NPACK / 64), I_KV = (DM / 64) * (2048 / 64);
        constexpr int NITEMS = I_IN + I_KV;
        {
            TrRegs cur_t; int it = gw;
            if (it < NITEMS) { if (it < I_IN) p0_tr_load(cur_t, w_in, IN_COLS, NPACK / 64, 1, it, lane); else p0_tr_load(cur_t, a.in[9], 2048, 2048 / 64, 0, it - I_IN, lane); }
            while (it < NITEMS) {
                TrRegs nxt_t; const int nit = it + ngw;
                if (nit < NITEMS) { if (nit < I_IN) p0_tr_load(nxt_t, w_in, IN_COLS, NPACK / 64, 1, nit, lane); else p0_tr_load(nxt_t, a.in[9], 2048, 2048 / 64, 0, nit - I_IN, lane); }
                if (it < I_IN) p0_tr_store(cur_t, DM, NPACK / 64, g1, WinT, 0, scr, it, lane); else p0_tr_store(cur_t, DM, 2048 / 64, a.in[8], WinT, NPACK, scr, it - I_IN, lane);
                cur_t = nxt_t; it = nit;
            }
        }
    }
    SEAM(0);
    if (IN(1)) { pg8::SchedP1 S{(unsigned)WS_HB, (unsigned)WS_WIN, G, c}; pg8::EpiP1 E{proj, gates, kv, vmT, a.in[6], a.in[7], a.in[10], a.in[11], a.in[5]}; pg8::gemm_phase<pg8::EpiP1, pg8::SchedP1, true, true, true>(ws, lds, DM, DM, DM, S, E);
        constexpr int NUNITS1 = pg8::P1_NUNITS;
        const int nfull = NUNITS1 % G;
        if (nfull == 0 || c >= nfull) {
            FRESH_TID();
            const int f = nfull ? c - nfull : c, nf = nfull ? G - nfull : G;
            for (int bh = f; bh < BATCH * FH; bh += nf) { elem_scan(bh, tid, lf, nck, (LAS float*)(lds + pg8::XCH_OFF)); __syncthreads(); }
            LAS unsigned* scr = (LAS unsigned*)(lds + wave * 8448);
            constexpr int I_C3 = 3 * (1024 / 64) * (DM / 64), I_O = (DM / 64) * (DM / 64), I_UP = (DM / 64) * (DFF / 64), I_ALL = I_C3 + I_O + I_UP;
#define TC_DESC(r, src, ldw, K, nblk, g, dst, it) do { \
                if ((r) < I_C3) { const int s_ = (r) / (I_C3 / 3); src = 12 + s_; ldw = DM; K = 1024; nblk = DM / 64; g = 0; dst = WS_WC + (size_t)s_ * DM * 1024 * 2; it = (r) - s_ * (I_C3 / 3); } \
                else if ((r) < I_C3 + I_O) { src = 15; ldw = DM; K = DM; nblk = DM / 64; g = 0; dst = WS_WOUT; it = (r) - I_C3; } \
                else { src = 17; ldw = DFF; K = DM; nblk = DFF / 64; g = 1; dst = WS_WUP; it = (r) - I_C3 - I_O; } } while (0)
            struct TcD { int src, ld, K, nb, g, it; size_t dst; };
            const int stride = nf * NWAVES;
            TrRegs t0, t1, t2; TcD d0{12, DM, 1024, DM / 64, 0, 0, WS_WC}, d1 = d0, d2 = d0;
            int r0 = f * NWAVES + wave, r1 = r0 + stride, r2 = r1 + stride;
            if (r0 < I_ALL) { TC_DESC(r0, d0.src, d0.ld, d0.K, d0.nb, d0.g, d0.dst, d0.it); p0_tr_load(t0, a.in[d0.src], d0.ld, d0.nb, 0, d0.it, lane); }
            if (r1 < I_ALL) { TC_DESC(r1, d1.src, d1.ld, d1.K, d1.nb, d1.g, d1.dst, d1.it); p0_tr_load(t1, a.in[d1.src], d1.ld, d1.nb, 0, d1.it, lane); }
#pragma unroll 1
            while (r0 < I_ALL) {
                if (r2 < I_ALL) { TC_DESC(r2, d2.src, d2.ld, d2.K, d2.nb, d2.g, d2.dst, d2.it); p0_tr_load(t2, a.in[d2.src], d2.ld, d2.nb, 0, d2.it, lane); }
                p0_tr_store(t0, d0.K, d0.nb, d0.g ? a.in[16] : nullptr, (bf16_t*)(ws + d0.dst), 0, scr, d0.it, lane);
                t0 = t1; d0 = d1; r0 = r1; t1 = t2; d1 = d2; r1 = r2; r2 += stride;
            }
#undef TC_DESC
        }
    }
    SEAM(1);
    if (IN(3)) {
        constexpr int Q_FOX = 256, Q_CONV = Q_FOX + 256, Q_MEM = Q_CONV + 128, Q_END = Q_MEM + 256;
        unsigned* qctr = (unsigned*)(ws + WS_CTL) + 4096;
#pragma unroll 1
        for (;;) {
            __syncthreads();
            int moff = MISC_OFF + 64; asm volatile("" : "+s"(moff));
            volatile LAS unsigned* mbox = (volatile LAS unsigned*)(lds + moff);
            if (threadIdx.x == 0) *mbox = atomicAdd(qctr, 1u);
            __syncthreads();
            const int it = __builtin_amdgcn_readfirstlane((int)*mbox);
            if (it >= Q_END) break;
            if (it < Q_FOX) fox::phase_item((FLAS char*)lds, proj, nck, a.in[6], a.in[7], it & 15, 15 - (it >> 4));
            else if (it < Q_CONV) { const int L = it - Q_FOX; pg8::Unit u; u.pm = L >> 3; u.pn = L & 7; u.seg = 0;
                u.A = (unsigned)WS_PROJ + ((unsigned)u.pm * 256 * PJ + PC_BG) * 2; u.B = (unsigned)WS_WC + (unsigned)u.pn * 256 * 1024 * 2;
                pg8::SchedOne S{u}; pg8::EpiP3 E{gates, (bf16_t*)a.out, merged}; pg8::gemm_phase(ws, lds, PJ, 1024, 1024, S, E); }
            else if (it < Q_MEM) { const int f = it - Q_CONV, b = f >> 6, hm = (f >> 4) & 3, qb = f & 15;
                { pg8::Unit u; u.pm = b * 16 + qb; u.pn = 0; u.seg = hm;
                  u.A = (unsigned)WS_PROJ + ((unsigned)u.pm * 256 * PJ + PC_MQ + hm * MD) * 2; u.B = (unsigned)WS_KV + ((unsigned)b * MT * 2048 + hm * MD) * 2;
                  pg8::SchedOne S{u}; pg8::EpiMemS E{PM}; pg8::gemm_phase(ws, lds, PJ, 2048, MD, S, E); }
                { pg8::Unit u; u.pm = b * 16 + qb; u.pn = 0; u.seg = hm;
                  u.A = (unsigned)WS_PM + ((unsigned)u.pm * 256 * 1024 + hm * MT) * 2; u.B = (unsigned)WS_VMT + (unsigned)(b * MH + hm) * MD * MT * 2;
                  pg8::SchedOne S{u}; pg8::EpiPlain E{proj + PC_MQ + hm * MD, PJ}; pg8::gemm_phase(ws, lds, 1024, MT, MT, S, E); } }
            else { FRESH_TID();
                LAS unsigned* scr = (LAS unsigned*)(lds + wave * 8448);
                const int i0 = (it - Q_MEM) * 16 + wave * 2;
                TrRegs ta, tb; p0_tr_load(ta, a.in[18], DM, DM / 64, 0, i0, lane); p0_tr_load(tb, a.in[18], DM, DM / 64, 0, i0 + 1, lane);
                p0_tr_store(ta, DFF, DM / 64, nullptr, (bf16_t*)(ws + WS_WDN), 0, scr, i0, lane); p0_tr_store(tb, DFF, DM / 64, nullptr, (bf16_t*)(ws + WS_WDN), 0, scr, i0 + 1, lane); }
        }
    }
    SEAM(3);
    if (IN(4)) { pg8::SchedP3 S{(unsigned)WS_PROJ, (unsigned)WS_WC, G, c}; pg8::EpiP3 E{gates, (bf16_t*)a.out, merged}; pg8::gemm_phase(ws, lds, PJ, 1024, 1024, S, E); }
    SEAM(4);
    if (IN(5)) { pg8::SchedG S{(unsigned)WS_MERGED, (unsigned)WS_WOUT, DM, DM, M / 256, DM / 256, G, c}; pg8::EpiP4 E{(const float*)(ws + WS_RV), x1b, ssp}; pg8::gemm_phase(ws, lds, DM, DM, DM, S, E); }
    SEAM(5);
    if (IN(6)) { pg8::SchedG S{(unsigned)WS_X1B, (unsigned)WS_WUP, DM, DM, M / 256, DFF / 256, G, c}; pg8::EpiP5 E{ssp, U}; pg8::gemm_phase<pg8::EpiP5, pg8::SchedG, true, true, true>(ws, lds, DM, DM, DM, S, E); }
    SEAM(6);
    if (IN(7)) { pg8::SchedG S{(unsigned)WS_U, (unsigned)WS_WDN, DFF, DFF, M / 256, DM / 256, G, c}; pg8::EpiP6 E{a.out, x1b}; pg8::gemm_phase(ws, lds, DFF, DFF, DFF, S, E); }
#undef IN
#undef SEAM
}

#ifndef N_LAUNCHES
#define N_LAUNCHES 1
#endif
extern "C" void kernel_launch(void* const* d_in, const int* in_sizes, int n_in, void* d_out, int out_size, void* d_ws, size_t ws_size, hipStream_t stream) {
    if (n_in != 19 || in_sizes[0] != M * DM || out_size != M * DM || ws_size < WS_END) {
        fprintf(stderr, "kernel_launch: unexpected shapes (n_in %d, in0 %d, out %d, ws %zu < %zu)\n", n_in, n_in > 0 ? in_sizes[0] : -1, out_size, ws_size, (size_t)WS_END); return; }
    static bool attr = false; static int grid = 256;
    if (!attr) { attr = true;
        if (hipFuncSetAttribute((const void*)mega, hipFuncAttributeMaxDynamicSharedMemorySize, LDS_BYTES) != hipSuccess) fprintf(stderr, "kernel_launch: hipFuncSetAttribute(mega) failed\n");
        int dev = 0, cus = 0; if (hipGetDevice(&dev) == hipSuccess && hipDeviceGetAttribute(&cus, hipDeviceAttributeMultiprocessorCount, dev) == hipSuccess && cus > 0) grid = cus; }
    if (grid < pg8::P1_NTRI) { fprintf(stderr, "kernel_launch: grid %d < %d conv-branch unit triples\n", grid, pg8::P1_NTRI); return; }
    Args ka{}; for (int i = 0; i < 19; ++i) ka.in[i] = (const float*)d_in[i]; ka.out = (float*)d_out; ka.ws = (unsigned char*)d_ws;
    if (N_LAUNCHES == 1) {
        (void)hipMemsetAsync((char*)d_ws + WS_CTL, 0, 65536, stream);
        ka.ph_lo = 0; ka.ph_hi = NPH; hipLaunchKernelGGL(mega, dim3(grid), dim3(NWAVES * 64), LDS_BYTES, stream, ka);
    } else {
        for (int p = 0; p < NPH; ++p) { ka.ph_lo = p; ka.ph_hi = p + 1; hipLaunchKernelGGL(mega, dim3(grid), dim3(NWAVES * 64), LDS_BYTES, stream, ka); }
    }
}
```

Before: 1.082 ms.

## Fuse branch merge into segmented K-loop, quantize gates to bytes, rework projection schedule

Several ideas land together. The separate conv-output GEMM and three-pass merge become one segmented GEMM: three K-segments (conv, fox, mem) are accumulated in one pass, with the accumulator rescaled between segments by ratios of 8-bit sigmoid gates, so the temp round-trips go away. Gates are now stored as uint8 instead of bf16, and the conv epilogue reuses neighbour rows through DPP rotates instead of extra global loads. The projection phase gets an aligned static unit map with dynamic dealing, an early-ready counter and boundary-row fixups, and weight transposes are moved into the attention queue. This adds gate quantization error and requires exactly 256 workgroups.

```diff
diff --git a/kernel.hip b/kernel.hip
--- a/kernel.hip
+++ b/kernel.hip
@@ -39,6 +39,7 @@
 constexpr size_t WS_NCK = WS_LF + 256 * 1024;
 constexpr size_t WS_RV = WS_LF + 512 * 1024;
 constexpr size_t WS_SSP = 407 * MiB;
+constexpr size_t WS_BGE = WS_LF + 768 * 1024;
 constexpr size_t WS_END = 408 * MiB;
 constexpr size_t WS_MERGED = WS_WIN;
 constexpr size_t WS_U = WS_PROJ;
@@ -103,8 +104,9 @@
     pm = fm + ((wgid % nig) % gsz); pn = (wgid % nig) / gsz;
 }
 __device__ __forceinline__ unsigned cvt_pk_bf16(float lo, float hi) { unsigned r; asm volatile("v_cvt_pk_bf16_f32 %0, %1, %2" : "=v"(r) : "v"(lo), "v"(hi)); return r; }
-template <class Epi, class Sched, bool ALIGN_EPI = true, bool SP2 = true, bool PEEL = false>
-__device__ __forceinline__ void gemm_phase(unsigned char* wsb, PG8_LAS unsigned char* lds, const int lda, const int ldb, const int K, const Sched& S, const Epi& E) {
+template <class S> struct sched_has_ready { template <class T> static char f(decltype(&T::ready)); template <class T> static long f(...); static constexpr bool value = sizeof(f<S>(nullptr)) == 1; };
+template <class Epi, class Sched, bool ALIGN_EPI = true, bool SP2 = true, bool PEEL = false, int NSEG = 1>
+__device__ __forceinline__ void gemm_phase(unsigned char* wsb, PG8_LAS unsigned char* lds, const int lda, const int ldb, const int K, const Sched& S, const Epi& E, const unsigned segA = 0u, const unsigned segB = 0u) {
     int tid_ = threadIdx.x; asm volatile("" : "+v"(tid_));
     asm volatile("" : "+s"(wsb));
     const Rsrc rs = __builtin_amdgcn_make_buffer_rsrc((void*)wsb, 0, -1, 0x00020000);
@@ -158,11 +160,12 @@
     }
     for (;;) {
         const bool has_next = S.next(ui + 1, nxt);
-        const unsigned nA = has_next ? nxt.A : cA, nB = has_next ? nxt.B : cB;
-#define PG8_TRIP(t, W) do { \
+        const unsigned dmy = (unsigned)(nt - 2) * kstep;
+        const unsigned nA = has_next ? nxt.A : cA + dmy, nB = has_next ? nxt.B : cB + dmy;
+#define PG8_TRIP(t, W, BA, BB, NA, NB) do { \
             const bool last = ((t) == nt - 2); \
-            const unsigned a1 = cA + (unsigned)((t) + 1) * kstep; \
-            const unsigned a2 = last ? nA : cA + (unsigned)((t) + 2) * kstep, b2 = last ? nB : cB + (unsigned)((t) + 2) * kstep; \
+            const unsigned a1 = (BA) + (unsigned)((t) + 1) * kstep; \
+            const unsigned a2 = last ? (NA) : (BA) + (unsigned)((t) + 2) * kstep, b2 = last ? (NB) : (BB) + (unsigned)((t) + 2) * kstep; \
             const unsigned a3 = a2 + kstep, b3 = b2 + kstep; \
             PG8_LDB(B0, 0, 0); PG8_LDB(B1, 0, 1); PG8_SCHED; PG8_LDA(At, 0, 0); PG8_STAGE(PG8_SA(1, 1), a1 + hstepA, voffA); \
             PG8_WAIT_V(W); PG8_WAIT_L(0); PG8_BAR; PG8_MMA(0, 0, At, B0); PG8_MMA(0, 1, At, B1); PG8_BAR; PG8_SCHED; \
@@ -173,12 +176,24 @@
             PG8_LDA(At, 1, 1); PG8_STAGE(PG8_SB(1, 0), b3, voffB); PG8_STAGE(PG8_SB(1, 1), b3 + hstepB, voffB); PG8_STAGE(PG8_SA(1, 0), a3, voffA); \
             PG8_WAIT_V(8); PG8_WAIT_L(0); PG8_BAR; PG8_MMA(1, 0, At, B0); PG8_MMA(1, 1, At, B1); PG8_BAR; PG8_SCHED; } while (0)
         static_assert(SP2, "this build keeps only the two-MFMA-blocks-per-barrier-pair schedule");
-        int t0 = 0;
-        if constexpr (PEEL) { if (ui > 0) { PG8_TRIP(0, 24); t0 = 2; } }
-        for (int t = t0; t < nt; t += 2) PG8_TRIP(t, 8);
+        if constexpr (NSEG == 1) {
+            int t0 = 0;
+            if constexpr (PEEL) { if (ui > 0) { PG8_TRIP(0, 24, cA, cB, nA, nB); t0 = 2; } }
+            for (int t = t0; t < nt; t += 2) PG8_TRIP(t, 8, cA, cB, nA, nB);
+        } else {
+            static_assert(!PEEL || NSEG == 1, "segmented units are not peeled");
+#pragma unroll 1
+            for (int sg = 0; sg < NSEG; ++sg) {
+                if (sg) E.mid(acc, cur, sg, wr, wc, fr, fq);
+                const unsigned sA = cA + (unsigned)sg * segA, sB = cB + (unsigned)sg * segB;
+                const unsigned xA = sg == NSEG - 1 ? nA : sA + segA, xB = sg == NSEG - 1 ? nB : sB + segB;
+                for (int t = 0; t < nt; t += 2) PG8_TRIP(t, 8, sA, sB, xA, xB);
+            }
+        }
 #undef PG8_TRIP
         if constexpr (ALIGN_EPI) { if (wr == 0) PG8_BAR; }
         E(acc, cur, wr, wc, fr, fq, lds);
+        if constexpr (sched_has_ready<Sched>::value) { if (ui == Sched::READY_UNIT) { PG8_WAIT_V(0); PG8_BAR; S.ready(); } }
         if (!has_next) break;
 #pragma unroll
         for (int a = 0; a < 2; ++a)
@@ -208,14 +223,14 @@
 typedef f32x4 Acc[2][2][4][2];
 constexpr int XCH_OFF = 131072 + 1024;
 
-struct EpiP1 { bf16_t* proj; bf16_t* gates; bf16_t* kv; bf16_t* vmT; const float* fqg; const float* fkg; const float* mqg; const float* mkg; const float* conv_w;
+struct EpiP1 { bf16_t* proj; unsigned char* gates; bf16_t* kv; bf16_t* vmT; const float* fqg; const float* fkg; const float* mqg; const float* mkg; const float* conv_w;
     __device__ __forceinline__ void operator()(Acc& acc, const Unit& u, int wr, int wc, int fr, int fq, PG8_LAS unsigned char* lds) const {
         asm volatile("" : "+v"(fr), "+v"(fq));
         bf16_t* base; int ldc; int kind = 0; int colt = u.pn * BM;
         if (u.seg == 1) { base = kv; ldc = 2048; kind = 3; }
         else if (u.seg == 2) { base = vmT + (size_t)u.pn * (MD * MT); ldc = MT; colt = 0; }
         else if (u.pn < PJ / BM) { base = proj; ldc = PJ; kind = u.seg >= 4 ? u.seg : ((u.pn >= PC_FQ / BM && u.pn < PC_FV / BM) ? 2 : (u.pn >= PC_MQ / BM ? 3 : 0)); }
-        else { base = gates; ldc = NG; colt -= PJ; kind = 1; }
+        else { base = proj; ldc = NG; colt -= PJ; kind = 1; }
         const int row0 = u.pm + wr * 64 + fr, col0 = colt + wc * 32 + 8 * fq;
         if (kind == 4) {
 #pragma unroll
@@ -238,25 +253,39 @@
         }
         if (kind == 5) {
             const bool first = (u.pm & (SEQ - 1)) == 0;
+            if (!first && wr == 0 && fr < 2) {
+#pragma unroll
+                for (int bj = 0; bj < 2; ++bj) { const f32x4 b0 = acc[0][bj][0][0], b1 = acc[0][bj][0][1];
+                    u32x4 wb; wb.x = cvt_pk_bf16(b0[0], b0[1]); wb.y = cvt_pk_bf16(b0[2], b0[3]); wb.z = cvt_pk_bf16(b1[0], b1[1]); wb.w = cvt_pk_bf16(b1[2], b1[3]);
+                    *(u32x4*)((char*)base + (WS_BGE - WS_PROJ) + (unsigned)(((u.pm >> 8) * 2 + fr) * CW + col0 + bj * HALF) * 2u) = wb; } }
+#define P1_ROR(x, n) (unsigned)__builtin_amdgcn_update_dpp(0, (int)(x), 0x120 + (n), 0xf, 0xf, false)
 #pragma unroll
             for (int bj = 0; bj < 2; ++bj) { const int ch = col0 + bj * HALF;
                 const f32x4 k0a = *(const f32x4*)(conv_w + ch), k0b = *(const f32x4*)(conv_w + ch + 4), k1a = *(const f32x4*)(conv_w + CW + ch), k1b = *(const f32x4*)(conv_w + CW + ch + 4),
                             k2a = *(const f32x4*)(conv_w + 2 * CW + ch), k2b = *(const f32x4*)(conv_w + 2 * CW + ch + 4);
-#pragma unroll
-                for (int ai = 0; ai < 2; ++ai) { u32x4 Uq[4][3];
-#pragma unroll
-                    for (int m = 0; m < 4; ++m) { const int row = row0 + ai * HALF + m * 16; const unsigned o0 = (unsigned)(row * PJ + PC_V + ch) * 2u;
-                        Uq[m][0] = *(const u32x4*)((const char*)base + o0); Uq[m][1] = *(const u32x4*)((const char*)base + (row >= 1 ? o0 - 2u * PJ : o0)); Uq[m][2] = *(const u32x4*)((const char*)base + (row >= 2 ? o0 - 4u * PJ : o0)); }
+                u32x4 U[2][5];
+#pragma unroll
+                for (int ai = 0; ai < 2; ++ai)
+#pragma unroll
+                    for (int j = 0; j < 5; ++j) { const int row = row0 + ai * HALF + (j - 1) * 16;
+                        U[ai][j] = *(const u32x4*)((const char*)base + (unsigned)((row >= 0 ? row : 0) * PJ + PC_V + ch) * 2u); }
+#pragma unroll
+                for (int ai = 0; ai < 2; ++ai)
 #pragma unroll
                     for (int m = 0; m < 4; ++m) { const int row = row0 + ai * HALF + m * 16, t = row & (SEQ - 1), lr = ai * HALF + wr * 64 + m * 16 + fr;
-                        const u32x4 Z = {0u, 0u, 0u, 0u};
-                        float a0[8], a1[8], a2[8]; unpack8(Uq[m][0], a0); unpack8(t >= 1 ? Uq[m][1] : Z, a1); unpack8(t >= 2 ? Uq[m][2] : Z, a2);
+                        u32x4 q1, q2;
+#pragma unroll
+                        for (int d = 0; d < 4; ++d) { const unsigned cu = U[ai][m + 1][d], pv = U[ai][m][d];
+                            const unsigned c1 = P1_ROR(cu, 1), p1 = P1_ROR(pv, 1), c2 = P1_ROR(cu, 2), p2 = P1_ROR(pv, 2);
+                            q1[d] = t >= 1 ? (fr >= 1 ? c1 : p1) : 0u; q2[d] = t >= 2 ? (fr >= 2 ? c2 : p2) : 0u; }
+                        float a0[8], a1[8], a2[8]; unpack8(U[ai][m + 1], a0); unpack8(q1, a1); unpack8(q2, a2);
                         f32x4 v0 = acc[ai][bj][m][0], v1 = acc[ai][bj][m][1];
 #pragma unroll
                         for (int e = 0; e < 4; ++e) { v0[e] *= k2a[e] * a0[e] + k1a[e] * a1[e] + k0a[e] * a2[e]; v1[e] *= k2b[e] * a0[4 + e] + k1b[e] * a1[4 + e] + k0b[e] * a2[4 + e]; }
                         u32x4 w; w.x = cvt_pk_bf16(v0[0], v0[1]); w.y = cvt_pk_bf16(v0[2], v0[3]); w.z = cvt_pk_bf16(v1[0], v1[1]); w.w = cvt_pk_bf16(v1[2], v1[3]);
                         if (first || lr >= 2) *(u32x4*)((char*)base + (unsigned)(row * PJ + ch) * 2u) = w; }
-                    asm volatile("" ::: "memory"); } }
+                asm volatile("" ::: "memory"); }
+#undef P1_ROR
             return;
         }
         if (kind >= 2) {
@@ -297,7 +326,20 @@
                         *(u32x4*)(rowp + bj * HALF) = w; } }
             return;
         }
-        const bool sig = kind == 1;
+        if (kind == 1) {
+#pragma unroll
+            for (int ai = 0; ai < 2; ++ai)
+#pragma unroll
+                for (int m = 0; m < 4; ++m)
+#pragma unroll
+                    for (int bj = 0; bj < 2; ++bj) { const f32x4 v0 = acc[ai][bj][m][0], v1 = acc[ai][bj][m][1]; unsigned q[8];
+#pragma unroll
+                        for (int e = 0; e < 4; ++e) { q[e] = (unsigned)fmaxf(255.f * __builtin_amdgcn_rcpf(1.f + __builtin_amdgcn_exp2f(-LOG2E * v0[e])) + 0.5f, 1.f); q[4 + e] = (unsigned)fmaxf(255.f * __builtin_amdgcn_rcpf(1.f + __builtin_amdgcn_exp2f(-LOG2E * v1[e])) + 0.5f, 1.f); }
+                        u32x2 w; w.x = q[0] | (q[1] << 8) | (q[2] << 16) | (q[3] << 24); w.y = q[4] | (q[5] << 8) | (q[6] << 16) | (q[7] << 24);
+                        *(u32x2*)(gates + (size_t)(row0 + ai * HALF + m * 16) * NG + col0 + bj * HALF) = w; }
+            return;
+        }
+        const bool sig = false;
 #pragma unroll
         for (int ai = 0; ai < 2; ++ai)
 #pragma unroll
@@ -310,58 +352,74 @@
                     u32x4 w; w.x = cvt_pk_bf16(v0[0], v0[1]); w.y = cvt_pk_bf16(v0[2], v0[3]); w.z = cvt_pk_bf16(v1[0], v1[1]); w.w = cvt_pk_bf16(v1[2], v1[3]);
                     *(u32x4*)(rowp + bj * HALF) = w; } }
     } };
-constexpr int P1_NTRI = BATCH * 17 * 4, P1_NPOOL = (M / BM) * ((NPACK - 3 * CW) / BM) + 16, P1_NUNITS = 3 * P1_NTRI + P1_NPOOL;
-struct SchedP1 { unsigned hb, W; int G, c;
+constexpr int P1_NTRI = BATCH * 16 * 4, P1_NPOOL = (M / BM) * ((NPACK - 3 * CW) / BM) + 16, P1_NUNITS = 3 * P1_NTRI + P1_NPOOL;
+constexpr int P1_STATIC = 6, P1_NDEAL = 18;
+struct SchedP1 { unsigned hb, W; int G, c; unsigned* rdy; unsigned xoff, nloc;
+    static constexpr int READY_UNIT = 3;
+    __device__ __forceinline__ void ready() const { if (threadIdx.x == 0) {
+        const unsigned old = __hip_atomic_fetch_add(rdy - 4109 + xoff, 1u, __ATOMIC_RELAXED, __HIP_MEMORY_SCOPE_AGENT);
+        if (old + 1u == nloc) { __builtin_amdgcn_fence(__ATOMIC_RELEASE, "agent"); (void)__hip_atomic_fetch_add(rdy, nloc, __ATOMIC_RELAXED, __HIP_MEMORY_SCOPE_AGENT); } } }
+    __device__ __forceinline__ bool pool(int p, Unit& u) const {
+        constexpr int nM = M / BM, nN = (NPACK - 3 * CW) / BM, NMAIN = nM * nN;
+        if (p >= 16 + NMAIN) return false;
+        if (p >= 16) { int pm, pn; tile_of(p - 16, nM, nN, pm, pn); u.pm = pm * BM; u.pn = pn + 3 * CW / BM; u.seg = 0; u.A = hb + (unsigned)u.pm * DM * 2; u.B = W + (unsigned)u.pn * BM * DM * 2; return true; }
+        const int b = p >> 3, hm = p & 3;
+        if ((p & 4) == 0) { u.seg = 1; u.pm = b * MT; u.pn = hm; u.A = hb + (unsigned)(M + b * MT) * DM * 2; u.B = W + (unsigned)(NPACK + hm * MD) * DM * 2; }
+        else { u.seg = 2; u.pm = 0; u.pn = b * MH + hm; u.A = W + (unsigned)(NPACK + MH * MD + hm * MD) * DM * 2; u.B = hb + (unsigned)(M + b * MT) * DM * 2; }
+        return true; }
     __device__ __forceinline__ bool next(int i, Unit& u) const {
-        constexpr int nM = M / BM, nN = (NPACK - 3 * CW) / BM, NMAIN = nM * nN;
         int p;
+        if (i >= P1_STATIC) return false;
         if (i < 3) {
-            if (c < P1_NTRI) { const int j = c & 3, q = c >> 2, b = q / 17, ti = q - 17 * b;
-                u.pm = b * SEQ + (ti < 16 ? 254 * ti : SEQ - BM); u.pn = (i == 0 ? 4 : (i == 1 ? 8 : 0)) + j; u.seg = i == 0 ? 0 : 3 + i;
+            if (c < P1_NTRI) {
+                const int x = c & 7, y = c >> 3, q = 4 * x + (y >> 2), j = y & 3;
+                u.pm = q * BM; u.pn = (i == 0 ? 4 : (i == 1 ? 8 : 0)) + j; u.seg = i == 0 ? 0 : 3 + i;
                 u.A = hb + (unsigned)u.pm * DM * 2; u.B = W + (unsigned)u.pn * BM * DM * 2; return true; }
             p = i * (G - P1_NTRI) + (c - P1_NTRI);
         } else p = 3 * (G - P1_NTRI) + (i - 3) * G + c;
-        if (p >= 16 + NMAIN) return false;
-        if (p >= 16) { int pm, pn; tile_of(p - 16, nM, nN, pm, pn); u.pm = pm * BM; u.pn = pn + 3 * CW / BM; u.seg = 0; u.A = hb + (unsigned)u.pm * DM * 2; u.B = W + (unsigned)u.pn * BM * DM * 2; return true; }
-        const int r = p;
-        const int b = r >> 3, hm = r & 3;
-        if ((r & 4) == 0) { u.seg = 1; u.pm = b * MT; u.pn = hm; u.A = hb + (unsigned)(M + b * MT) * DM * 2; u.B = W + (unsigned)(NPACK + hm * MD) * DM * 2; }
-        else { u.seg = 2; u.pm = 0; u.pn = b * MH + hm; u.A = W + (unsigned)(NPACK + MH * MD + hm * MD) * DM * 2; u.B = hb + (unsigned)(M + b * MT) * DM * 2; }
-        return true; } };
-
-struct EpiP3 { const bf16_t* gates; bf16_t* tmp; bf16_t* merged;
+        return pool(p, u); } };
+
+struct EpiMerge { const unsigned char* gates; bf16_t* merged;
+    __device__ __forceinline__ void mid(Acc& acc, const Unit& u, int sg, int wr, int wc, int fr, int fq) const {
+        asm volatile("" : "+v"(fr), "+v"(fq));
+        const int row0 = u.pm * BM + wr * 64 + fr, col0 = u.pn * BM + wc * 32 + 8 * fq + (sg - 1) * DM;
+#pragma unroll
+        for (int ai = 0; ai < 2; ++ai) { u32x2 Ga[4][2], Gb[4][2];
+#pragma unroll
+            for (int m = 0; m < 4; ++m)
+#pragma unroll
+                for (int bj = 0; bj < 2; ++bj) { const unsigned char* gp = gates + (size_t)(row0 + ai * HALF + m * 16) * NG + col0 + bj * HALF; Ga[m][bj] = *(const u32x2*)gp; Gb[m][bj] = *(const u32x2*)(gp + DM); }
+#pragma unroll
+            for (int m = 0; m < 4; ++m)
+#pragma unroll
+                for (int bj = 0; bj < 2; ++bj)
+#pragma unroll
+                    for (int e = 0; e < 4; ++e) {
+                        acc[ai][bj][m][0][e] *= (float)((Ga[m][bj].x >> (8 * e)) & 0xffu) * __builtin_amdgcn_rcpf((float)((Gb[m][bj].x >> (8 * e)) & 0xffu));
+                        acc[ai][bj][m][1][e] *= (float)((Ga[m][bj].y >> (8 * e)) & 0xffu) * __builtin_amdgcn_rcpf((float)((Gb[m][bj].y >> (8 * e)) & 0xffu)); }
+            asm volatile("" ::: "memory"); }
+    }
     __device__ __forceinline__ void operator()(Acc& acc, const Unit& u, int wr, int wc, int fr, int fq, PG8_LAS unsigned char*) const {
         asm volatile("" : "+v"(fr), "+v"(fq));
         const int row0 = u.pm * BM + wr * 64 + fr, col0 = u.pn * BM + wc * 32 + 8 * fq;
-#pragma unroll
-        for (int ai = 0; ai < 2; ++ai) { u32x4 Gq[4][2], Tq[4][2];
+        u32x2 G[2][4][2];
+#pragma unroll
+        for (int ai = 0; ai < 2; ++ai)
 #pragma unroll
             for (int m = 0; m < 4; ++m)
 #pragma unroll
-                for (int bj = 0; bj < 2; ++bj) { const size_t row = (size_t)(row0 + ai * HALF + m * 16); const int col = col0 + bj * HALF;
-                    Gq[m][bj] = *(const u32x4*)(gates + row * NG + u.seg * DM + col); if (u.seg > 0) Tq[m][bj] = *(const u32x4*)(tmp + row * DM + col); }
+                for (int bj = 0; bj < 2; ++bj) G[ai][m][bj] = *(const u32x2*)(gates + (size_t)(row0 + ai * HALF + m * 16) * NG + 2 * DM + col0 + bj * HALF);
+#pragma unroll
+        for (int ai = 0; ai < 2; ++ai)
 #pragma unroll
             for (int m = 0; m < 4; ++m)
 #pragma unroll
-                for (int bj = 0; bj < 2; ++bj) { const size_t row = (size_t)(row0 + ai * HALF + m * 16); const int col = col0 + bj * HALF;
-                    float g[8]; unpack8(Gq[m][bj], g);
-                    f32x4 v0 = acc[ai][bj][m][0], v1 = acc[ai][bj][m][1];
-#pragma unroll
-                    for (int e = 0; e < 4; ++e) { v0[e] *= g[e]; v1[e] *= g[4 + e]; }
-                    if (u.seg > 0) { float t[8]; unpack8(Tq[m][bj], t);
-#pragma unroll
-                        for (int e = 0; e < 4; ++e) { v0[e] += t[e]; v1[e] += t[4 + e]; } }
+                for (int bj = 0; bj < 2; ++bj) { f32x4 v0 = acc[ai][bj][m][0], v1 = acc[ai][bj][m][1];
+#pragma unroll
+                    for (int e = 0; e < 4; ++e) { v0[e] *= (float)((G[ai][m][bj].x >> (8 * e)) & 0xffu) * (1.f / 255.f); v1[e] *= (float)((G[ai][m][bj].y >> (8 * e)) & 0xffu) * (1.f / 255.f); }
                     u32x4 w; w.x = cvt_pk_bf16(v0[0], v0[1]); w.y = cvt_pk_bf16(v0[2], v0[3]); w.z = cvt_pk_bf16(v1[0], v1[1]); w.w = cvt_pk_bf16(v1[2], v1[3]);
-                    if (u.seg < 2) *(u32x4*)(tmp + row * DM + col) = w; else *(u32x4*)(merged + row * DM + col) = w; }
-            asm volatile("" ::: "memory"); }
+                    *(u32x4*)(merged + (size_t)(row0 + ai * HALF + m * 16) * DM + col0 + bj * HALF) = w; }
     } };
-struct SchedP3 { unsigned proj, Wc; int G, c;
-    __device__ __forceinline__ bool next(int i, Unit& u) const {
-        const int ti = i / 2, seg = 1 + (i - 2 * ti), L = ti * G + c; constexpr int nM = M / BM, nN = DM / BM;
-        if (L >= nM * nN) return false;
-        tile_of(L, nM, nN, u.pm, u.pn); u.seg = seg;
-        const int acol = seg == 0 ? PC_BG : (seg == 1 ? PC_FQ : PC_MQ);
-        u.A = proj + ((unsigned)u.pm * BM * PJ + acol) * 2; u.B = Wc + ((unsigned)seg * DM * 1024 + (unsigned)u.pn * BM * 1024) * 2; return true; } };
 
 struct SchedG { unsigned A, B; int lda, ldb, nM, nN, G, c;
     __device__ __forceinline__ bool next(int i, Unit& u) const {
@@ -392,17 +450,27 @@
                 if (fq == 0) ssp[row * 32 + u.pn * 4 + wc] = s; }
             asm volatile("" ::: "memory"); }
     } };
+__device__ __forceinline__ void p5_rtable(const float* __restrict__ ssp, int pm, PG8_LAS unsigned char* lds) {
+    int t = threadIdx.x; asm volatile("" : "+v"(t));
+    PG8_LAS float* T = (PG8_LAS float*)(lds + XCH_OFF);
+    if (t < BM) { const float* p = ssp + (size_t)(pm * BM + t) * 32; float s = 0.f;
+#pragma unroll
+        for (int j = 0; j < 8; ++j) { const f32x4 v = *(const f32x4*)(p + 4 * j); s += (v[0] + v[1]) + (v[2] + v[3]); }
+        T[t] = rsqrtf(s * (1.f / DM) + EPS); }
+    if (t == 0) *(PG8_LAS int*)(lds + XCH_OFF + 1024) = pm;
+}
 struct EpiP5 { const float* ssp; bf16_t* U;
-    __device__ __forceinline__ void operator()(Acc& acc, const Unit& u, int wr, int wc, int fr, int fq, PG8_LAS unsigned char*) const {
+    __device__ __forceinline__ void operator()(Acc& acc, const Unit& u, int wr, int wc, int fr, int fq, PG8_LAS unsigned char* lds) const {
+        asm volatile("" : "+v"(fr), "+v"(fq));
+        if (*(volatile PG8_LAS int*)(lds + XCH_OFF + 1024) != u.pm) {
+            __builtin_amdgcn_s_barrier(); p5_rtable(ssp, u.pm, lds); asm volatile("s_waitcnt lgkmcnt(0)" ::: "memory"); __builtin_amdgcn_s_barrier(); }
+        const PG8_LAS float* T = (const PG8_LAS float*)(lds + XCH_OFF);
         const int row0 = u.pm * BM + wr * 64 + fr, col0 = u.pn * BM + wc * 32 + 8 * fq;
 #pragma unroll
         for (int ai = 0; ai < 2; ++ai)
 #pragma unroll
             for (int m = 0; m < 4; ++m) { const size_t row = (size_t)(row0 + ai * HALF + m * 16);
-                const f32x4 p0 = *(const f32x4*)(ssp + row * 32 + fq * 8), p1 = *(const f32x4*)(ssp + row * 32 + fq * 8 + 4);
-                float s = (p0[0] + p0[1]) + (p0[2] + p0[3]) + (p1[0] + p1[1]) + (p1[2] + p1[3]);
-                s += __shfl_xor(s, 16); s += __shfl_xor(s, 32);
-                const float r = rsqrtf(s * (1.f / DM) + EPS);
+                const float r = T[ai * HALF + wr * 64 + m * 16 + fr];
 #pragma unroll
                 for (int bj = 0; bj < 2; ++bj) { f32x4 v0 = acc[ai][bj][m][0] * r, v1 = acc[ai][bj][m][1] * r;
 #pragma unroll
@@ -646,12 +714,22 @@
 #pragma unroll
     for (int r = 0; r < 16; ++r) rli[r] = __builtin_amdgcn_rcpf(li_l[crow(r, hi)]);
     bf16_t* Ow = cur.base + PC_FQ + (size_t)(cur.P0 + wid * QBLK) * PJ;
-#pragma unroll
-    for (int r = 0; r < 16; ++r) { const int orow = crow(r, hi);
-#pragma unroll
-        for (int d0 = 0; d0 < 4; ++d0) { const float v = o[d0][r] * rli[r];
-            const float vn = __shfl_xor(v, 1);
-            if ((r32 & 1) == 0) *(unsigned*)(Ow + (unsigned)(orow * PJ + d0 * 32 + r32)) = cvtpk(v, vn); } }
+    FLAS char* st = lds + LDS_NEED + wid * (16 * 272);
+    FRESH(te_);
+#pragma unroll
+    for (int ps = 0; ps < 2; ++ps) {
+#pragma unroll
+        for (int r8 = 0; r8 < 8; ++r8) { const int r = ps * 8 + r8, lrow = crow(r, hi) - 16 * ps;
+#pragma unroll
+            for (int d0 = 0; d0 < 4; ++d0) { const float v = o[d0][r] * rli[r]; *(FLAS bf16_t*)(st + lrow * 272 + (d0 * 32 + r32) * 2) = (bf16_t)(cvtpk(v, v) & 0xffffu); } }
+        asm volatile("s_waitcnt lgkmcnt(0)" ::: "memory");
+        u32x4 w[4];
+#pragma unroll
+        for (int i = 0; i < 4; ++i) w[i] = *(FLAS const u32x4*)(st + (((te_ & 63) >> 4) + 4 * i) * 272 + (te_ & 15) * 16);
+        asm volatile("s_waitcnt lgkmcnt(0)" ::: "memory");
+#pragma unroll
+        for (int i = 0; i < 4; ++i) *(u32x4*)(Ow + (unsigned)((16 * ps + ((te_ & 63) >> 4) + 4 * i) * PJ + (te_ & 15) * 8)) = w[i];
+    }
     __syncthreads();
 #undef RESC
 #undef KBASE
@@ -677,6 +755,7 @@
 }
 }
 
+constexpr int UP_SPLIT = 13 * (DFF / 64);
 constexpr int NWAVES = 8, LDS_BYTES = 147456, RING_BYTES = 131072, MISC_OFF = RING_BYTES + 320;
 #define GAS __attribute__((address_space(1)))
 #define LAS __attribute__((address_space(3)))
@@ -688,15 +767,18 @@
 #define XB_TOPGEN   3392
 #define XCD_BAR_WORDS 3456
 #define XB_SPIN_CAP (1u << 18)
+#define XB_NONCANON 3520
+#define XB_P4DONE 3584
+#define XB_LCNT(k, j) (5120 + 64 * (32 * (k) + (j)))
 __device__ __forceinline__ unsigned xb_ld(unsigned* p)              { return __hip_atomic_load(p, __ATOMIC_RELAXED, __HIP_MEMORY_SCOPE_AGENT); }
 __device__ __forceinline__ unsigned xb_add(unsigned* p, unsigned v) { return __hip_atomic_fetch_add(p, v, __ATOMIC_RELAXED, __HIP_MEMORY_SCOPE_AGENT); }
 __device__ __forceinline__ unsigned xb_xcc_id() { return (unsigned)__builtin_amdgcn_s_getreg((3 << 11) | 20) & 0xFu; }
-#define XB_SPIN(cond, bar) do { unsigned _sp = 0; while (cond) { __builtin_amdgcn_s_sleep(1); \
+#define XB_SPIN(cond, bar) do { unsigned _sp = 0; while (cond) { __builtin_amdgcn_s_sleep(6); \
     if ((++_sp & 255u) == 0u) { if (xb_ld(&(bar)[XB_TMO])) break; if (_sp > XB_SPIN_CAP) { atomicAdd(&(bar)[XB_TMO], 1u); break; } } } } while (0)
 struct XcdBarrier { unsigned* bar; unsigned x; volatile LAS unsigned* st; };
 __device__ __forceinline__ XcdBarrier xcd_barrier_post(unsigned* bar, volatile LAS unsigned* st) {
     XcdBarrier b; b.bar = bar; b.x = xb_xcc_id(); b.st = st;
-    if (threadIdx.x == 0) (void)xb_add(&bar[XB_XCNT(b.x)], 1u);
+    if (threadIdx.x == 0) { (void)xb_add(&bar[XB_XCNT(b.x)], 1u); if (b.x != (blockIdx.x & 7u)) (void)xb_add(&bar[XB_NONCANON], 1u); }
     return b;
 }
 __device__ __forceinline__ void xcd_barrier_complete(unsigned* bar, unsigned x, unsigned& nloc, unsigned& nx) {
@@ -741,6 +823,21 @@
     __syncthreads();
 }
 
+__device__ __forceinline__ void xcd_local_barrier(const XcdBarrier& b, int k) {
+    asm volatile("s_waitcnt vmcnt(0)" ::: "memory");
+    __syncthreads();
+    if (threadIdx.x == 0) {
+        const unsigned pid = 4u * (blockIdx.x & 7u) + ((blockIdx.x >> 3) & 3u);
+        unsigned* cnt = &b.bar[XB_LCNT(k, pid)];
+        if (k == 0) (void)xb_add(&b.bar[XB_P4DONE], 1u);
+        (void)xb_add(cnt, 1u);
+        XB_SPIN(xb_ld(cnt) < 8u, b.bar);
+        __builtin_amdgcn_fence(__ATOMIC_ACQUIRE, "agent");
+        asm volatile("s_waitcnt vmcnt(0)" ::: "memory");
+    }
+    __syncthreads();
+}
+
 struct TrRegs { f32x4 v[16]; };
 __device__ __forceinline__ void p0_tr_load(TrRegs& R, const float* __restrict__ W, int ldw, int nblk, int remap, int item, int lane) {
     const int kb = item / nblk, nb = item - kb * nblk, k0 = 64 * kb, n0 = 64 * nb;
@@ -750,6 +847,7 @@
 #pragma unroll
     for (int i = 0; i < 8; ++i) { R.v[2 * i] = __builtin_nontemporal_load((const f32x4*)(wp + (size_t)(8 * i) * ldw)); R.v[2 * i + 1] = __builtin_nontemporal_load((const f32x4*)(wp + (size_t)(8 * i + 1) * ldw)); }
 }
+template <bool NT = false>
 __device__ __forceinline__ void p0_tr_store(const TrRegs& R, int K, int nblk, const float* __restrict__ g, bf16_t* __restrict__ WT, int row_off, LAS unsigned* scr, int item, int lane) {
     const int kb = item / nblk, nb = item - kb * nblk, k0 = 64 * kb, n0 = 64 * nb;
     const int kr = lane >> 4, nc = (lane & 15) * 4;
@@ -765,7 +863,7 @@
 #pragma unroll
     for (int j = 0; j < 8; ++j) { const int n = (lane >> 3) + 8 * j; const LAS unsigned* s = scr + n * 33 + 4 * cch;
         u32x4 o; o.x = s[0]; o.y = s[1]; o.z = s[2]; o.w = s[3];
-        *(u32x4*)(WT + (size_t)(row_off + n0 + n) * K + k0 + 8 * cch) = o; }
+        if constexpr (NT) __builtin_nontemporal_store(o, (u32x4*)(WT + (size_t)(row_off + n0 + n) * K + k0 + 8 * cch)); else *(u32x4*)(WT + (size_t)(row_off + n0 + n) * K + k0 + 8 * cch) = o; }
     asm volatile("s_waitcnt lgkmcnt(0)" ::: "memory");
 }
 __device__ __forceinline__ void p0_transpose_item(const float* __restrict__ W, int ldw, int K, int nblk, const float* __restrict__ g, bf16_t* __restrict__ WT, int row_off, int remap, LAS unsigned* scr, int item, int lane) {
@@ -821,7 +919,7 @@
     unsigned char* ws = a.ws;
     const int G = gridDim.x, c = blockIdx.x;
 #define FRESH_TID() int tid = threadIdx.x; asm volatile("" : "+v"(tid)); const int lane = tid & 63; const int wave = __builtin_amdgcn_readfirstlane(tid >> 6); (void)lane; (void)wave;
-    bf16_t* hb = (bf16_t*)(ws + WS_HB); bf16_t* proj = (bf16_t*)(ws + WS_PROJ); bf16_t* gates = (bf16_t*)(ws + WS_GATES); bf16_t* kv = (bf16_t*)(ws + WS_KV); bf16_t* vmT = (bf16_t*)(ws + WS_VMT); bf16_t* PM = (bf16_t*)(ws + WS_PM);
+    bf16_t* hb = (bf16_t*)(ws + WS_HB); bf16_t* proj = (bf16_t*)(ws + WS_PROJ); unsigned char* gates = ws + WS_GATES; bf16_t* kv = (bf16_t*)(ws + WS_KV); bf16_t* vmT = (bf16_t*)(ws + WS_VMT); bf16_t* PM = (bf16_t*)(ws + WS_PM);
     float* lf = (float*)(ws + WS_LF); float* nck = (float*)(ws + WS_NCK);
     float* ssp = (float*)(ws + WS_SSP); bf16_t* merged = (bf16_t*)(ws + WS_MERGED); bf16_t* U = (bf16_t*)(ws + WS_U); bf16_t* x1b = (bf16_t*)(ws + WS_X1B);
     volatile LAS unsigned* MISC = (volatile LAS unsigned*)(lds + MISC_OFF);
@@ -831,15 +929,18 @@
     XcdBarrier bar; bar.bar = (unsigned*)(ws + WS_CTL); bar.x = 0; bar.st = nullptr;
     if (multi) bar = xcd_barrier_post((unsigned*)(ws + WS_CTL), MISC + 8);
 #define IN(k) (a.ph_lo <= (k) && (k) < a.ph_hi)
-#define SEAM(k) do { if (IN(k) && IN((k) + 1)) xcd_barrier(bar); } while (0)
+#define SEAM(k) do { if (IN(k) && IN((k) + 1)) { if ((k) >= 4 && canon) xcd_local_barrier(bar, (k) - 4); else xcd_barrier(bar); } } while (0)
+    bool canon = false;
     if (IN(0)) {
         FRESH_TID();
         const float* x = a.in[0]; const float* mem = a.in[1]; const float* g1 = a.in[2]; const float* w_in = a.in[3]; const float* b_f = a.in[4];
         __syncthreads();
         LAS float* wfs = (LAS float*)lds;
         const int gw = c * NWAVES + wave, ngw = G * NWAVES;
-        RowRegs cur; int row = gw;
-        if (row < M + BATCH * MT) p0_row_load(cur, row, lane, x, mem);
+        const int RPB = (M + BATCH * MT + G - 1) / G, row_end = (c + 1) * RPB < M + BATCH * MT ? (c + 1) * RPB : M + BATCH * MT;
+        (void)gw; (void)ngw;
+        RowRegs cur; int row = c * RPB + wave;
+        if (row < row_end) p0_row_load(cur, row, lane, x, mem);
         { f32x4 wa[4], wb[4]; float gg[4];
 #pragma unroll
           for (int e = 0; e < 4; ++e) { const int k = 4 * tid + e; const float* p = w_in + (size_t)k * IN_COLS + OC_FL; wa[e] = *(const f32x4*)p; wb[e] = *(const f32x4*)(p + 4); gg[e] = g1[k]; }
@@ -847,61 +948,68 @@
 #pragma unroll
           for (int e = 0; e < 4; ++e) { *(LAS f32x4*)(wfs + ((((j * 4 + e) * 2 + 0) * 64 + l) * 4)) = wa[e] * gg[e]; *(LAS f32x4*)(wfs + ((((j * 4 + e) * 2 + 1) * 64 + l) * 4)) = wb[e] * gg[e]; } }
         __syncthreads();
-        while (row < M + BATCH * MT) {
-            RowRegs nxt; const int nrow = row + ngw;
-            if (nrow < M + BATCH * MT) p0_row_load(nxt, nrow, lane, x, mem);
+        while (row < row_end) {
+            RowRegs nxt; const int nrow = row + NWAVES;
+            if (nrow < row_end) p0_row_load(nxt, nrow, lane, x, mem);
             p0_row_proc(cur, row, lane, b_f, hb, lf, (float*)(ws + WS_RV), wfs);
             cur = nxt; row = nrow;
         }
-        __syncthreads();
-        LAS unsigned* scr = (LAS unsigned*)(lds + wave * 8448);
+        LAS unsigned* scr = (LAS unsigned*)(lds + (wave < 7 ? 65536 + wave * 8448 : 132096));
         bf16_t* WinT = (bf16_t*)(ws + WS_WIN);
         constexpr int I_IN = (DM / 64) * (NPACK / 64), I_KV = (DM / 64) * (2048 / 64);
         constexpr int NITEMS = I_IN + I_KV;
         {
-            TrRegs cur_t; int it = gw;
-            if (it < NITEMS) { if (it < I_IN) p0_tr_load(cur_t, w_in, IN_COLS, NPACK / 64, 1, it, lane); else p0_tr_load(cur_t, a.in[9], 2048, 2048 / 64, 0, it - I_IN, lane); }
-            while (it < NITEMS) {
-                TrRegs nxt_t; const int nit = it + ngw;
-                if (nit < NITEMS) { if (nit < I_IN) p0_tr_load(nxt_t, w_in, IN_COLS, NPACK / 64, 1, nit, lane); else p0_tr_load(nxt_t, a.in[9], 2048, 2048 / 64, 0, nit - I_IN, lane); }
+            const int IPB = (NITEMS + G - 1) / G, it_end = (c + 1) * IPB < NITEMS ? (c + 1) * IPB : NITEMS;
+            TrRegs cur_t; int it = c * IPB + ((wave + 6) & 7);
+            if (it < it_end) { if (it < I_IN) p0_tr_load(cur_t, w_in, IN_COLS, NPACK / 64, 1, it, lane); else p0_tr_load(cur_t, a.in[9], 2048, 2048 / 64, 0, it - I_IN, lane); }
+            while (it < it_end) {
+                TrRegs nxt_t; const int nit = it + NWAVES;
+                if (nit < it_end) { if (nit < I_IN) p0_tr_load(nxt_t, w_in, IN_COLS, NPACK / 64, 1, nit, lane); else p0_tr_load(nxt_t, a.in[9], 2048, 2048 / 64, 0, nit - I_IN, lane); }
                 if (it < I_IN) p0_tr_store(cur_t, DM, NPACK / 64, g1, WinT, 0, scr, it, lane); else p0_tr_store(cur_t, DM, 2048 / 64, a.in[8], WinT, NPACK, scr, it - I_IN, lane);
                 cur_t = nxt_t; it = nit;
             }
         }
     }
     SEAM(0);
-    if (IN(1)) { pg8::SchedP1 S{(unsigned)WS_HB, (unsigned)WS_WIN, G, c}; pg8::EpiP1 E{proj, gates, kv, vmT, a.in[6], a.in[7], a.in[10], a.in[11], a.in[5]}; pg8::gemm_phase<pg8::EpiP1, pg8::SchedP1, true, true, true>(ws, lds, DM, DM, DM, S, E);
-        constexpr int NUNITS1 = pg8::P1_NUNITS;
-        const int nfull = NUNITS1 % G;
-        if (nfull == 0 || c >= nfull) {
-            FRESH_TID();
-            const int f = nfull ? c - nfull : c, nf = nfull ? G - nfull : G;
-            for (int bh = f; bh < BATCH * FH; bh += nf) { elem_scan(bh, tid, lf, nck, (LAS float*)(lds + pg8::XCH_OFF)); __syncthreads(); }
-            LAS unsigned* scr = (LAS unsigned*)(lds + wave * 8448);
-            constexpr int I_C3 = 3 * (1024 / 64) * (DM / 64), I_O = (DM / 64) * (DM / 64), I_UP = (DM / 64) * (DFF / 64), I_ALL = I_C3 + I_O + I_UP;
-#define TC_DESC(r, src, ldw, K, nblk, g, dst, it) do { \
-                if ((r) < I_C3) { const int s_ = (r) / (I_C3 / 3); src = 12 + s_; ldw = DM; K = 1024; nblk = DM / 64; g = 0; dst = WS_WC + (size_t)s_ * DM * 1024 * 2; it = (r) - s_ * (I_C3 / 3); } \
-                else if ((r) < I_C3 + I_O) { src = 15; ldw = DM; K = DM; nblk = DM / 64; g = 0; dst = WS_WOUT; it = (r) - I_C3; } \
-                else { src = 17; ldw = DFF; K = DM; nblk = DFF / 64; g = 1; dst = WS_WUP; it = (r) - I_C3 - I_O; } } while (0)
-            struct TcD { int src, ld, K, nb, g, it; size_t dst; };
-            const int stride = nf * NWAVES;
-            TrRegs t0, t1, t2; TcD d0{12, DM, 1024, DM / 64, 0, 0, WS_WC}, d1 = d0, d2 = d0;
-            int r0 = f * NWAVES + wave, r1 = r0 + stride, r2 = r1 + stride;
-            if (r0 < I_ALL) { TC_DESC(r0, d0.src, d0.ld, d0.K, d0.nb, d0.g, d0.dst, d0.it); p0_tr_load(t0, a.in[d0.src], d0.ld, d0.nb, 0, d0.it, lane); }
-            if (r1 < I_ALL) { TC_DESC(r1, d1.src, d1.ld, d1.K, d1.nb, d1.g, d1.dst, d1.it); p0_tr_load(t1, a.in[d1.src], d1.ld, d1.nb, 0, d1.it, lane); }
-#pragma unroll 1
-            while (r0 < I_ALL) {
-                if (r2 < I_ALL) { TC_DESC(r2, d2.src, d2.ld, d2.K, d2.nb, d2.g, d2.dst, d2.it); p0_tr_load(t2, a.in[d2.src], d2.ld, d2.nb, 0, d2.it, lane); }
-                p0_tr_store(t0, d0.K, d0.nb, d0.g ? a.in[16] : nullptr, (bf16_t*)(ws + d0.dst), 0, scr, d0.it, lane);
-                t0 = t1; d0 = d1; r0 = r1; t1 = t2; d1 = d2; r1 = r2; r2 += stride;
-            }
-#undef TC_DESC
-        }
-    }
-    SEAM(1);
+    if (multi) { if (threadIdx.x == 0) MISC[12] = (G == 256 && xb_ld(&bar.bar[XB_NONCANON]) == 0u) ? 1u : 0u; __syncthreads(); canon = MISC[12] != 0u; }
+    if (IN(1)) { unsigned* dq = (unsigned*)(ws + WS_CTL) + 4100;
+        if (c < BATCH * FH) { FRESH_TID(); __syncthreads(); elem_scan(c, tid, lf, nck, (LAS float*)(lds + pg8::XCH_OFF)); __syncthreads(); }
+        pg8::SchedP1 S{(unsigned)WS_HB, (unsigned)WS_WIN, G, c, dq + 9, (unsigned)__builtin_amdgcn_readfirstlane((int)(3648u + 16u * bar.x)), (unsigned)__builtin_amdgcn_readfirstlane((int)MISC[8])}; pg8::EpiP1 E{proj, gates, kv, vmT, a.in[6], a.in[7], a.in[10], a.in[11], a.in[5]};
+        pg8::gemm_phase<pg8::EpiP1, pg8::SchedP1, true, true, true>(ws, lds, DM, DM, DM, S, E);
+        {
+            __syncthreads();
+            volatile LAS unsigned* mb = (volatile LAS unsigned*)(lds + MISC_OFF + 80);
+            if (threadIdx.x == 0) *mb = atomicAdd(dq + (c & 7), 1u);
+            __syncthreads();
+            const int k = __builtin_amdgcn_readfirstlane((int)*mb);
+            pg8::Unit u7;
+            if (k < pg8::P1_NDEAL && S.pool(3 * (G - pg8::P1_NTRI) + (pg8::P1_STATIC - 3) * G + 8 * k + (c & 7), u7)) { pg8::SchedOne S7{u7}; pg8::gemm_phase<pg8::EpiP1, pg8::SchedOne>(ws, lds, DM, DM, DM, S7, E); }
+        }
+    }
+    if (IN(1) && IN(3)) {
+        __syncthreads();
+        if (threadIdx.x == 0) { unsigned* rdy = (unsigned*)(ws + WS_CTL) + 4109; XB_SPIN(xb_ld(rdy) < (unsigned)G, bar.bar); __builtin_amdgcn_fence(__ATOMIC_ACQUIRE, "agent"); asm volatile("s_waitcnt vmcnt(0)" ::: "memory"); }
+        __syncthreads();
+    }
     if (IN(3)) {
-        constexpr int Q_FOX = 256, Q_CONV = Q_FOX + 256, Q_MEM = Q_CONV + 128, Q_END = Q_MEM + 256;
+        constexpr int I_C3 = 3 * (1024 / 64) * (DM / 64), I_O = (DM / 64) * (DM / 64), I_UP = (DM / 64) * (DFF / 64), I_DN = (DFF / 64) * (DM / 64), I_ALL = I_C3 + I_O + I_UP + I_DN;
+        static_assert(I_C3 % 16 == 0 && I_O % 16 == 0 && I_UP % 16 == 0 && I_DN % 16 == 0, "chunks do not straddle weights");
+        constexpr int Q_FOX = 256, Q_MEM = Q_FOX + 128, Q_END = Q_MEM + I_ALL / 16;
         unsigned* qctr = (unsigned*)(ws + WS_CTL) + 4096;
+        if (c < 30) {
+            const int pmf = c + 1 + (c >= 15 ? 1 : 0), t = threadIdx.x, r = t >> 8, ch = (t & 255) * 4, row = pmf * 256 + r;
+            const bf16_t* up = proj + (size_t)row * PJ + PC_V + ch; const float* cw = a.in[5];
+            const u32x2 U0 = *(const u32x2*)up, U1 = *(const u32x2*)(up - PJ), U2 = *(const u32x2*)(up - 2 * PJ), Bq = *(const u32x2*)((const bf16_t*)(ws + WS_BGE) + (size_t)(pmf * 2 + r) * CW + ch);
+            const f32x4 k0 = *(const f32x4*)(cw + ch), k1 = *(const f32x4*)(cw + CW + ch), k2 = *(const f32x4*)(cw + 2 * CW + ch);
+            float y[4];
+#pragma unroll
+            for (int e = 0; e < 4; ++e) {
+                const float u0 = __uint_as_float((e & 1) ? (U0[e >> 1] & 0xffff0000u) : (U0[e >> 1] << 16)), u1 = __uint_as_float((e & 1) ? (U1[e >> 1] & 0xffff0000u) : (U1[e >> 1] << 16)),
+                            u2 = __uint_as_float((e & 1) ? (U2[e >> 1] & 0xffff0000u) : (U2[e >> 1] << 16)), bg = __uint_as_float((e & 1) ? (Bq[e >> 1] & 0xffff0000u) : (Bq[e >> 1] << 16));
+                y[e] = bg * (k2[e] * u0 + k1[e] * u1 + k0[e] * u2); }
+            u32x2 w; w.x = pg8::cvt_pk_bf16(y[0], y[1]); w.y = pg8::cvt_pk_bf16(y[2], y[3]);
+            *(u32x2*)(proj + (size_t)row * PJ + PC_BG + ch) = w;
+        }
 #pragma unroll 1
         for (;;) {
             __syncthreads();
@@ -912,10 +1020,7 @@
             const int it = __builtin_amdgcn_readfirstlane((int)*mbox);
             if (it >= Q_END) break;
             if (it < Q_FOX) fox::phase_item((FLAS char*)lds, proj, nck, a.in[6], a.in[7], it & 15, 15 - (it >> 4));
-            else if (it < Q_CONV) { const int L = it - Q_FOX; pg8::Unit u; u.pm = L >> 3; u.pn = L & 7; u.seg = 0;
-                u.A = (unsigned)WS_PROJ + ((unsigned)u.pm * 256 * PJ + PC_BG) * 2; u.B = (unsigned)WS_WC + (unsigned)u.pn * 256 * 1024 * 2;
-                pg8::SchedOne S{u}; pg8::EpiP3 E{gates, (bf16_t*)a.out, merged}; pg8::gemm_phase(ws, lds, PJ, 1024, 1024, S, E); }
-            else if (it < Q_MEM) { const int f = it - Q_CONV, b = f >> 6, hm = (f >> 4) & 3, qb = f & 15;
+            else if (it < Q_MEM) { const int f = it - Q_FOX, b = f >> 6, hm = (f >> 4) & 3, qb = f & 15;
                 { pg8::Unit u; u.pm = b * 16 + qb; u.pn = 0; u.seg = hm;
                   u.A = (unsigned)WS_PROJ + ((unsigned)u.pm * 256 * PJ + PC_MQ + hm * MD) * 2; u.B = (unsigned)WS_KV + ((unsigned)b * MT * 2048 + hm * MD) * 2;
                   pg8::SchedOne S{u}; pg8::EpiMemS E{PM}; pg8::gemm_phase(ws, lds, PJ, 2048, MD, S, E); }
@@ -924,17 +1029,27 @@
                   pg8::SchedOne S{u}; pg8::EpiPlain E{proj + PC_MQ + hm * MD, PJ}; pg8::gemm_phase(ws, lds, 1024, MT, MT, S, E); } }
             else { FRESH_TID();
                 LAS unsigned* scr = (LAS unsigned*)(lds + wave * 8448);
-                const int i0 = (it - Q_MEM) * 16 + wave * 2;
-                TrRegs ta, tb; p0_tr_load(ta, a.in[18], DM, DM / 64, 0, i0, lane); p0_tr_load(tb, a.in[18], DM, DM / 64, 0, i0 + 1, lane);
-                p0_tr_store(ta, DFF, DM / 64, nullptr, (bf16_t*)(ws + WS_WDN), 0, scr, i0, lane); p0_tr_store(tb, DFF, DM / 64, nullptr, (bf16_t*)(ws + WS_WDN), 0, scr, i0 + 1, lane); }
+                const int r = (it - Q_MEM) * 16 + wave * 2;
+                int src, ldw, K, nb, g, ci; size_t dst;
+                if (r < I_C3) { const int s_ = r / (I_C3 / 3); src = 12 + s_; ldw = DM; K = 1024; nb = DM / 64; g = 0; dst = WS_WC + (size_t)s_ * DM * 1024 * 2; ci = r - s_ * (I_C3 / 3); }
+                else if (r < I_C3 + I_O) { src = 15; ldw = DM; K = DM; nb = DM / 64; g = 0; dst = WS_WOUT; ci = r - I_C3; }
+                else if (r < I_C3 + I_O + I_UP) { src = 17; ldw = DFF; K = DM; nb = DFF / 64; g = 1; dst = WS_WUP; ci = r - I_C3 - I_O; }
+                else { src = 18; ldw = DM; K = DFF; nb = DM / 64; g = 0; dst = WS_WDN; ci = r - I_C3 - I_O - I_UP; }
+                TrRegs ta, tb; p0_tr_load(ta, a.in[src], ldw, nb, 0, ci, lane); p0_tr_load(tb, a.in[src], ldw, nb, 0, ci + 1, lane);
+                if (it - Q_MEM >= I_ALL / 16 - 256) { p0_tr_store<true>(ta, K, nb, g ? a.in[16] : nullptr, (bf16_t*)(ws + dst), 0, scr, ci, lane); p0_tr_store<true>(tb, K, nb, g ? a.in[16] : nullptr, (bf16_t*)(ws + dst), 0, scr, ci + 1, lane); }
+                else { p0_tr_store(ta, K, nb, g ? a.in[16] : nullptr, (bf16_t*)(ws + dst), 0, scr, ci, lane); p0_tr_store(tb, K, nb, g ? a.in[16] : nullptr, (bf16_t*)(ws + dst), 0, scr, ci + 1, lane); } }
         }
     }
     SEAM(3);
-    if (IN(4)) { pg8::SchedP3 S{(unsigned)WS_PROJ, (unsigned)WS_WC, G, c}; pg8::EpiP3 E{gates, (bf16_t*)a.out, merged}; pg8::gemm_phase(ws, lds, PJ, 1024, 1024, S, E); }
+    if (IN(4)) { pg8::SchedG S{(unsigned)(WS_PROJ + PC_BG * 2), (unsigned)WS_WC, PJ, 1024, M / 256, DM / 256, G, c}; pg8::EpiMerge E{gates, merged};
+        pg8::gemm_phase<pg8::EpiMerge, pg8::SchedG, true, true, false, 3>(ws, lds, PJ, 1024, 1024, S, E, (unsigned)((PC_FQ - PC_BG) * 2), (unsigned)(DM * 1024 * 2)); }
     SEAM(4);
     if (IN(5)) { pg8::SchedG S{(unsigned)WS_MERGED, (unsigned)WS_WOUT, DM, DM, M / 256, DM / 256, G, c}; pg8::EpiP4 E{(const float*)(ws + WS_RV), x1b, ssp}; pg8::gemm_phase(ws, lds, DM, DM, DM, S, E); }
     SEAM(5);
-    if (IN(6)) { pg8::SchedG S{(unsigned)WS_X1B, (unsigned)WS_WUP, DM, DM, M / 256, DFF / 256, G, c}; pg8::EpiP5 E{ssp, U}; pg8::gemm_phase<pg8::EpiP5, pg8::SchedG, true, true, true>(ws, lds, DM, DM, DM, S, E); }
+    if (IN(6) && canon) { if (threadIdx.x == 0) XB_SPIN(xb_ld(&bar.bar[XB_P4DONE]) < (unsigned)G, bar.bar); __syncthreads(); }
+    if (IN(6)) { pg8::SchedG S{(unsigned)WS_X1B, (unsigned)WS_WUP, DM, DM, M / 256, DFF / 256, G, c}; pg8::EpiP5 E{ssp, U};
+        { pg8::Unit u0; __syncthreads(); if (S.next(0, u0)) pg8::p5_rtable(ssp, u0.pm, lds); __syncthreads(); }
+        pg8::gemm_phase<pg8::EpiP5, pg8::SchedG, true, true, true>(ws, lds, DM, DM, DM, S, E); }
     SEAM(6);
     if (IN(7)) { pg8::SchedG S{(unsigned)WS_U, (unsigned)WS_WDN, DFF, DFF, M / 256, DM / 256, G, c}; pg8::EpiP6 E{a.out, x1b}; pg8::gemm_phase(ws, lds, DFF, DFF, DFF, S, E); }
 #undef IN
@@ -951,7 +1066,7 @@
     if (!attr) { attr = true;
         if (hipFuncSetAttribute((const void*)mega, hipFuncAttributeMaxDynamicSharedMemorySize, LDS_BYTES) != hipSuccess) fprintf(stderr, "kernel_launch: hipFuncSetAttribute(mega) failed\n");
         int dev = 0, cus = 0; if (hipGetDevice(&dev) == hipSuccess && hipDeviceGetAttribute(&cus, hipDeviceAttributeMultiprocessorCount, dev) == hipSuccess && cus > 0) grid = cus; }
-    if (grid < pg8::P1_NTRI) { fprintf(stderr, "kernel_launch: grid %d < %d conv-branch unit triples\n", grid, pg8::P1_NTRI); return; }
+    if (grid != 256) { fprintf(stderr, "kernel_launch: the projection phase's unit map is laid out for 256 workgroups (one per CU), device reports %d CUs\n", grid); return; }
     Args ka{}; for (int i = 0; i < 19; ++i) ka.in[i] = (const float*)d_in[i]; ka.out = (float*)d_out; ka.ws = (unsigned char*)d_ws;
     if (N_LAUNCHES == 1) {
         (void)hipMemsetAsync((char*)d_ws + WS_CTL, 0, 65536, stream);
```

Measured after the change: 1.013 ms. -6.4%, faster.
